# Kernel optimization log

Measured on AMD Instinct MI355X. Metric: run time of the kernel, lower is better.

The kernel has to match this reference:

```python
"""Hybrid decoder trunk: DEPTH interleaved layers cycling HGRN2 -> RG-LRU -> mLSTM token mixers.

Each layer (pre-RMSNorm, plain residual adds):
  x += 0.5 * SwiGLU_1(rms(x))            macaron first half-step FFN
  x += Mixer_{layer mod 3}(rms(x))       causal token mixer (A: HGRN2, B: RG-LRU, C: mLSTM)
  x += CrossAttn(rms(x), rms(mem))       4-head attention into 256 memory tokens
  x += 0.5 * SwiGLU_2(rms(x))            macaron second half-step FFN
followed by one final RMSNorm.

Inputs: x (BATCH, SEQ, D_MODEL) float32, mem (BATCH, 256, D_MODEL) float32, plus weights.
Output: (BATCH, SEQ, D_MODEL).
"""
import jax, jax.numpy as jnp
from jax import lax

D_MODEL = 2048
BATCH = 4
SEQ = 2048
DEPTH = 4

N_MEM = 256
N_MIXERS = 3
EPS = 1e-6
D_FF = ((8 * D_MODEL // 3 + 127) // 128) * 128

HG_HEAD = 128
HG_HEADS = D_MODEL // HG_HEAD
HG_WIDTH = HG_HEADS * HG_HEAD
HG_CHUNK = 64
F_FLOOR = 1e-12

LRU_WIDTH = D_MODEL
LRU_BLOCKS = 8
LRU_BLOCK = LRU_WIDTH // LRU_BLOCKS
CONV_W = 4
LRU_C = 8.0

ML_HEADS = 8
ML_DQK = D_MODEL // (2 * ML_HEADS)
ML_DV = D_MODEL // ML_HEADS
ML_HQK = ML_HEADS * ML_DQK
ML_HV = ML_HEADS * ML_DV
ML_IN = 2 * ML_HQK + 2 * ML_HV + 2 * ML_HEADS
ML_SPLITS = (ML_HQK, 2 * ML_HQK, 2 * ML_HQK + ML_HV, 2 * ML_HQK + 2 * ML_HV, 2 * ML_HQK + 2 * ML_HV + ML_HEADS)
ML_CHUNK = 64
GATE_CAP = 15.0
NEG_BIG = -1e30

XA_HEADS = 4
XA_HEAD = D_MODEL // XA_HEADS

N_A = (DEPTH + N_MIXERS - 1) // N_MIXERS
N_B = (DEPTH + N_MIXERS - 2) // N_MIXERS
N_C = DEPTH // N_MIXERS


def rmsnorm(x, g):
    xf = x.astype(jnp.float32)
    y = xf * lax.rsqrt(jnp.mean(xf * xf, axis=-1, keepdims=True) + EPS)
    return (y * g.astype(jnp.float32)).astype(x.dtype)


def head_rmsnorm(h, g):
    hf = h.astype(jnp.float32)
    return hf * lax.rsqrt(jnp.mean(hf * hf, axis=-1, keepdims=True) + EPS) * g.astype(jnp.float32)


def swiglu(x, w_gu, w_down):
    gate, up = jnp.split(x @ w_gu, 2, axis=-1)
    return (jax.nn.silu(gate) * up) @ w_down


def _chunk(t, n_chunks, heads, d):
    b = t.shape[0]
    return t.reshape(b, n_chunks, -1, heads, d).transpose(1, 0, 3, 2, 4)


def _chunk_gate(t, n_chunks, heads):
    b = t.shape[0]
    return t.reshape(b, n_chunks, -1, heads).transpose(1, 0, 3, 2)


def _unchunk(t):
    n, b, h, c, d = t.shape
    return t.transpose(1, 0, 3, 2, 4).reshape(b, n * c, h, d)


def hgrn2_mixer(x, w_in, g_norm, w_out, lb):
    """HGRN2: S_t = diag(f_t) S_{t-1} + (1-f_t) i_t^T, o_t = S_t^T q_t, chunkwise."""
    bsz, seq, _ = x.shape
    n = seq // HG_CHUNK
    proj = (x @ w_in).astype(jnp.float32)
    q, f_pre, v, g = jnp.split(proj, 4, axis=-1)
    q = jax.nn.silu(q)
    f = lb + (1.0 - lb) * jax.nn.sigmoid(f_pre)
    log_f = jnp.log(jnp.maximum(f, F_FLOOR))
    k = (1.0 - lb) * jax.nn.sigmoid(-f_pre)
    qc, kc, vc, lfc = (_chunk(t, n, HG_HEADS, HG_HEAD) for t in (q, k, v, log_f))
    causal = jnp.tril(jnp.ones((HG_CHUNK, HG_CHUNK), dtype=bool))[:, :, None]

    def step(state, inp):
        q_c, k_c, v_c, lf_c = inp
        b = jnp.cumsum(lf_c, axis=2)
        diff = b[:, :, :, None, :] - b[:, :, None, :, :]
        decay = jnp.where(causal, jnp.exp(jnp.where(causal, diff, 0.0)), 0.0)
        scores = jnp.einsum('bhtd,bhsd,bhtsd->bhts', q_c, k_c, decay)
        o = (jnp.einsum('bhts,bhsv->bhtv', scores, v_c)
             + jnp.einsum('bhtd,bhdv->bhtv', q_c * jnp.exp(b), state))
        b_last = b[:, :, -1:, :]
        new_state = (jnp.exp(b_last[:, :, 0, :])[..., None] * state
                     + jnp.einsum('bhsd,bhsv->bhdv', k_c * jnp.exp(b_last - b), v_c))
        return new_state, o

    s0 = jnp.zeros((bsz, HG_HEADS, HG_HEAD, HG_HEAD), jnp.float32)
    _, o = lax.scan(step, s0, (qc, kc, vc, lfc))
    o = head_rmsnorm(_unchunk(o), g_norm).reshape(bsz, seq, HG_WIDTH) * jax.nn.silu(g)
    return o.astype(x.dtype) @ w_out


def _lin_combine(left, right):
    a_l, b_l = left
    a_r, b_r = right
    return a_l * a_r, a_r * b_l + b_r


def rglru_mixer(x, w_in, conv_w, conv_b, w_a, b_a, w_x, b_x, lam, w_out):
    """Griffin recurrent block: gelu branch * RG-LRU(conv4(linear branch))."""
    bsz, seq, _ = x.shape
    gate_branch, u = jnp.split(x @ w_in, 2, axis=-1)
    u = lax.conv_general_dilated(u, conv_w[:, None, :], window_strides=(1,),
                                 padding=[(CONV_W - 1, 0)],
                                 dimension_numbers=('NWC', 'WIO', 'NWC'),
                                 feature_group_count=LRU_WIDTH) + conv_b
    u = u.astype(jnp.float32)
    ub = u.reshape(bsz, seq, LRU_BLOCKS, LRU_BLOCK)
    r = jax.nn.sigmoid(jnp.einsum('bsnc,ncd->bsnd', ub, w_a.astype(jnp.float32)).reshape(bsz, seq, LRU_WIDTH)
                       + b_a.astype(jnp.float32))
    i = jax.nn.sigmoid(jnp.einsum('bsnc,ncd->bsnd', ub, w_x.astype(jnp.float32)).reshape(bsz, seq, LRU_WIDTH)
                       + b_x.astype(jnp.float32))
    log_a = -LRU_C * r * jax.nn.softplus(-lam.astype(jnp.float32))
    a = jnp.exp(log_a)
    inp = jnp.sqrt(jnp.maximum(-jnp.expm1(2.0 * log_a), 0.0)) * (i * u)
    _, h = lax.associative_scan(_lin_combine, (a, inp), axis=1)
    y = jax.nn.gelu(gate_branch.astype(jnp.float32)) * h
    return y.astype(x.dtype) @ w_out


def _softcap(t):
    return GATE_CAP * jnp.tanh(t / GATE_CAP)


def mlstm_mixer(x, w_in, b_if, g_norm, w_out):
    """mLSTM matrix memory with exp input gate, sigmoid forget gate, max stabiliser; chunkwise."""
    bsz, seq, _ = x.shape
    n = seq // ML_CHUNK
    proj = (x @ w_in).astype(jnp.float32)
    q, k, v, o, ig, fg = jnp.split(proj, ML_SPLITS, axis=-1)
    b_if = b_if.astype(jnp.float32)
    ig = _softcap(ig + b_if[0])
    log_f = jax.nn.log_sigmoid(_softcap(fg + b_if[1]))
    k = k * (ML_DQK ** -0.5)
    qc = _chunk(q, n, ML_HEADS, ML_DQK)
    kc = _chunk(k, n, ML_HEADS, ML_DQK)
    vc = _chunk(v, n, ML_HEADS, ML_DV)
    igc = _chunk_gate(ig, n, ML_HEADS)
    lfc = _chunk_gate(log_f, n, ML_HEADS)
    causal = jnp.tril(jnp.ones((ML_CHUNK, ML_CHUNK), dtype=bool))

    def step(carry, inp):
        c_st, n_st, m_st = carry
        q_c, k_c, v_c, i_c, lf_c = inp
        b = jnp.cumsum(lf_c, axis=-1)
        d_mat = jnp.where(causal, b[..., :, None] - b[..., None, :] + i_c[..., None, :], NEG_BIG)
        inter = b + m_st[..., None]
        m_t = jnp.maximum(inter, jnp.max(d_mat, axis=-1))
        w_intra = jnp.where(causal, jnp.exp(jnp.minimum(d_mat - m_t[..., None], 0.0)), 0.0)
        w_inter = jnp.exp(inter - m_t)
        qk = jnp.einsum('bhtd,bhsd->bhts', q_c, k_c) * w_intra
        num = (jnp.einsum('bhts,bhsv->bhtv', qk, v_c)
               + w_inter[..., None] * jnp.einsum('bhtd,bhdv->bhtv', q_c, c_st))
        den = jnp.sum(qk, axis=-1) + w_inter * jnp.einsum('bhtd,bhd->bht', q_c, n_st)
        h = num / jnp.maximum(jnp.abs(den), jnp.exp(-m_t))[..., None]
        g = b[..., -1]
        upd = g[..., None] - b + i_c
        m_new = jnp.maximum(g + m_st, jnp.max(upd, axis=-1))
        w_upd = jnp.exp(upd - m_new[..., None])
        decay = jnp.exp(g + m_st - m_new)
        c_new = decay[..., None, None] * c_st + jnp.einsum('bhs,bhsd,bhsv->bhdv', w_upd, k_c, v_c)
        n_new = decay[..., None] * n_st + jnp.einsum('bhs,bhsd->bhd', w_upd, k_c)
        return (c_new, n_new, m_new), h

    carry0 = (jnp.zeros((bsz, ML_HEADS, ML_DQK, ML_DV), jnp.float32),
              jnp.zeros((bsz, ML_HEADS, ML_DQK), jnp.float32),
              jnp.zeros((bsz, ML_HEADS), jnp.float32))
    _, h = lax.scan(step, carry0, (qc, kc, vc, igc, lfc))
    h = head_rmsnorm(_unchunk(h), g_norm).reshape(bsz, seq, ML_HV) * jax.nn.sigmoid(o)
    return h.astype(x.dtype) @ w_out


def mem_cross_attention(x, mem_n, w_q, w_kv, w_o):
    bsz, seq, _ = x.shape
    q = (x @ w_q).reshape(bsz, seq, XA_HEADS, XA_HEAD)
    k, v = jnp.split(mem_n @ w_kv, 2, axis=-1)
    k = k.reshape(bsz, -1, XA_HEADS, XA_HEAD)
    v = v.reshape(bsz, -1, XA_HEADS, XA_HEAD)
    s = jnp.einsum('bshd,bmhd->bhsm', q, k).astype(jnp.float32) * (XA_HEAD ** -0.5)
    p = jax.nn.softmax(s, axis=-1).astype(v.dtype)
    o = jnp.einsum('bhsm,bmhd->bshd', p, v).reshape(bsz, seq, D_MODEL)
    return o @ w_o


def setup_inputs(seed: int = 0) -> dict:
    key = jax.random.key(seed)
    ks = iter(jax.random.split(key, 40))

    def nrm(shape, scale):
        return jax.random.normal(next(ks), shape, jnp.float32) * scale

    x = nrm((BATCH, SEQ, D_MODEL), 1.0)
    mem = nrm((BATCH, N_MEM, D_MODEL), 1.0)
    mem_norm_g = 1.0 + nrm((D_MODEL,), 0.02)
    norm_g = 1.0 + nrm((DEPTH, 4, D_MODEL), 0.02)
    final_norm_g = 1.0 + nrm((D_MODEL,), 0.02)
    ffn_w_gu = nrm((DEPTH, 2, D_MODEL, 2 * D_FF), D_MODEL ** -0.5)
    ffn_w_down = nrm((DEPTH, 2, D_FF, D_MODEL), D_FF ** -0.5)
    xa_w_q = nrm((DEPTH, D_MODEL, D_MODEL), D_MODEL ** -0.5)
    xa_w_kv = nrm((DEPTH, D_MODEL, 2 * D_MODEL), D_MODEL ** -0.5)
    xa_w_o = nrm((DEPTH, D_MODEL, D_MODEL), D_MODEL ** -0.5)
    hg_lb_param = nrm((DEPTH, HG_WIDTH), 0.1)
    hg_w_in = nrm((N_A, D_MODEL, 4 * HG_WIDTH), D_MODEL ** -0.5)
    hg_g_norm = 1.0 + nrm((N_A, HG_HEAD), 0.02)
    hg_w_out = nrm((N_A, HG_WIDTH, D_MODEL), HG_WIDTH ** -0.5)
    lru_w_in = nrm((N_B, D_MODEL, 2 * LRU_WIDTH), D_MODEL ** -0.5)
    lru_conv_w = nrm((N_B, CONV_W, LRU_WIDTH), CONV_W ** -0.5)
    lru_conv_b = nrm((N_B, LRU_WIDTH), 0.01)
    lru_w_a = nrm((N_B, LRU_BLOCKS, LRU_BLOCK, LRU_BLOCK), LRU_BLOCK ** -0.5)
    lru_b_a = nrm((N_B, LRU_WIDTH), 0.01)
    lru_w_x = nrm((N_B, LRU_BLOCKS, LRU_BLOCK, LRU_BLOCK), LRU_BLOCK ** -0.5)
    lru_b_x = nrm((N_B, LRU_WIDTH), 0.01)
    a0 = jax.random.uniform(next(ks), (N_B, LRU_WIDTH), jnp.float32, minval=0.9, maxval=0.999)
    lru_lambda = jnp.log(a0) - jnp.log1p(-a0)
    lru_w_out = nrm((N_B, LRU_WIDTH, D_MODEL), LRU_WIDTH ** -0.5)
    ml_w_in = nrm((N_C, D_MODEL, ML_IN), D_MODEL ** -0.5)
    ig_bias = nrm((N_C, ML_HEADS), 0.1)
    fg_bias = jnp.linspace(3.0, 6.0, ML_HEADS, dtype=jnp.float32)[None, :] + nrm((N_C, ML_HEADS), 0.1)
    ml_b_if = jnp.stack([ig_bias, fg_bias], axis=1)
    ml_g_norm = 1.0 + nrm((N_C, ML_DV), 0.02)
    ml_w_out = nrm((N_C, ML_HV, D_MODEL), ML_HV ** -0.5)
    return {
        "x": x, "mem": mem, "mem_norm_g": mem_norm_g, "norm_g": norm_g, "final_norm_g": final_norm_g,
        "ffn_w_gu": ffn_w_gu, "ffn_w_down": ffn_w_down,
        "xa_w_q": xa_w_q, "xa_w_kv": xa_w_kv, "xa_w_o": xa_w_o,
        "hg_lb_param": hg_lb_param, "hg_w_in": hg_w_in, "hg_g_norm": hg_g_norm, "hg_w_out": hg_w_out,
        "lru_w_in": lru_w_in, "lru_conv_w": lru_conv_w, "lru_conv_b": lru_conv_b,
        "lru_w_a": lru_w_a, "lru_b_a": lru_b_a, "lru_w_x": lru_w_x, "lru_b_x": lru_b_x,
        "lru_lambda": lru_lambda, "lru_w_out": lru_w_out,
        "ml_w_in": ml_w_in, "ml_b_if": ml_b_if, "ml_g_norm": ml_g_norm, "ml_w_out": ml_w_out,
    }


def reference(x, mem, mem_norm_g, norm_g, final_norm_g, ffn_w_gu, ffn_w_down,
              xa_w_q, xa_w_kv, xa_w_o,
              hg_lb_param, hg_w_in, hg_g_norm, hg_w_out,
              lru_w_in, lru_conv_w, lru_conv_b, lru_w_a, lru_b_a, lru_w_x, lru_b_x, lru_lambda, lru_w_out,
              ml_w_in, ml_b_if, ml_g_norm, ml_w_out):
    mem_n = rmsnorm(mem, mem_norm_g)
    lb_p = jax.nn.softmax(hg_lb_param.astype(jnp.float32), axis=0)
    lb_all = jnp.cumsum(lb_p, axis=0) - lb_p[0]

    for layer in range(DEPTH):
        kind = layer % N_MIXERS
        idx = layer // N_MIXERS
        x = x + 0.5 * swiglu(rmsnorm(x, norm_g[layer, 0]), ffn_w_gu[layer, 0], ffn_w_down[layer, 0])
        h = rmsnorm(x, norm_g[layer, 1])
        if kind == 0:
            h = hgrn2_mixer(h, hg_w_in[idx], hg_g_norm[idx], hg_w_out[idx], lb_all[layer])
        elif kind == 1:
            h = rglru_mixer(h, lru_w_in[idx], lru_conv_w[idx], lru_conv_b[idx], lru_w_a[idx], lru_b_a[idx],
                            lru_w_x[idx], lru_b_x[idx], lru_lambda[idx], lru_w_out[idx])
        else:
            h = mlstm_mixer(h, ml_w_in[idx], ml_b_if[idx], ml_g_norm[idx], ml_w_out[idx])
        x = x + h
        x = x + mem_cross_attention(rmsnorm(x, norm_g[layer, 2]), mem_n,
                                    xa_w_q[layer], xa_w_kv[layer], xa_w_o[layer])
        x = x + 0.5 * swiglu(rmsnorm(x, norm_g[layer, 3]), ffn_w_gu[layer, 1], ffn_w_down[layer, 1])
    return rmsnorm(x, final_norm_g)
```

## Files before the change

kernel.hip:

```cpp
#include <hip/hip_runtime.h>
#include <cstdio>
#include <cstdint>

#ifndef X_F32
#define X_F32 0
#endif
#ifndef MK_ONE_LAUNCH
#define MK_ONE_LAUNCH 1
#endif

#define LAS __attribute__((address_space(3)))
typedef unsigned short bf16;
typedef short bf16x8 __attribute__((ext_vector_type(8)));
typedef float f32x4 __attribute__((ext_vector_type(4)));
typedef float f32x2 __attribute__((ext_vector_type(2)));
typedef unsigned u32x4 __attribute__((ext_vector_type(4)));
typedef unsigned u32x2 __attribute__((ext_vector_type(2)));

constexpr int BATCH = 4, SEQ = 2048, D = 2048, DEPTH = 4, M = BATCH * SEQ;
constexpr int NMEM = 256, MMEM = BATCH * NMEM;
constexpr int DFF = 5504, NGU = 2 * DFF;
constexpr int HG_H = 16, HG_D = 128;
constexpr int ML_H = 8, ML_DQK = 128, ML_DV = 256, ML_IN = 6160, ML_PROJ = 6144;
constexpr int XA_H = 4, XA_D = 512;
constexpr float EPS = 1e-6f;
constexpr int LDS_BYTES = 147456;
constexpr int CTRL = LDS_BYTES - 512;

__device__ __forceinline__ unsigned pk2(float lo, float hi) { unsigned r; asm volatile("v_cvt_pk_bf16_f32 %0, %1, %2" : "=v"(r) : "v"(lo), "v"(hi)); return r; }
__device__ __forceinline__ float bflo(unsigned w) { return __uint_as_float(w << 16); }
__device__ __forceinline__ float bfhi(unsigned w) { return __uint_as_float(w & 0xffff0000u); }
__device__ __forceinline__ float sigmoidf_(float x) { return __builtin_amdgcn_rcpf(1.0f + __expf(-x)); }
__device__ __forceinline__ float siluf_(float x) { return x * sigmoidf_(x); }
__device__ __forceinline__ float gelu_tanh_(float x) { const float u = 0.7978845608028654f * (x + 0.044715f * x * x * x); const float t = 1.0f - 2.0f * __builtin_amdgcn_rcpf(__expf(2.0f * u) + 1.0f); return 0.5f * x * (1.0f + t); }
__device__ __forceinline__ float wave_sum(float v) {
#pragma unroll
    for (int o = 1; o < 64; o <<= 1) v += __shfl_xor(v, o);
    return v;
}
__device__ __forceinline__ float wave_max(float v) {
#pragma unroll
    for (int o = 1; o < 64; o <<= 1) v = fmaxf(v, __shfl_xor(v, o));
    return v;
}

__device__ __forceinline__ int lds_ld_i32(LAS unsigned char* p) { return __builtin_amdgcn_readfirstlane(*(volatile LAS int*)p); }
__device__ __forceinline__ const char* lds_ld_ptr(LAS unsigned char* p) { const unsigned lo = __builtin_amdgcn_readfirstlane(*(volatile LAS unsigned*)p), hi = __builtin_amdgcn_readfirstlane(*(volatile LAS unsigned*)(p + 4)); return (const char*)(((unsigned long long)hi << 32) | lo); }

namespace pg8 {
constexpr int BM = 256, BK = 64, HALF = 128, HTB = HALF * BK * 2, STAGE_BYTES = 8 * HTB, NXCD = 8, WGM = 8;
__host__ __device__ __forceinline__ int lds_byte(int r, int c) { const int st = (r >> 4) * 2 + (c >> 5), rr = r & 15, cc = c & 31, ob = rr * 64 + cc * 2; return st * 1024 + (ob ^ (((ob >> 9) & 1) << 5)); }
__host__ __device__ __forceinline__ void stage_rc(int b, int& R, int& C) { const int st = b / 1024, sb = b % 1024, swz = sb ^ (((sb >> 9) & 1) << 5); R = (st >> 1) * 16 + swz / 64; C = (st & 1) * 32 + (swz % 64) / 2; }
__host__ __device__ __forceinline__ int perm32(int rho) { const int n = rho >> 4, i = rho & 15; return 8 * (i >> 2) + 4 * n + (i & 3); }

struct Unit { int pm, pn, z; };

template <int LDA, int LDB, int MROWS, int NCOLS, int ZSHIFT = 30, int AZ = 0, int BPMSHIFT = 30, unsigned BPMSTRIDE = 0>
struct PlainSched {
    static constexpr int nM = MROWS / BM, nN = NCOLS / BM, nwg = nM * nN; static constexpr unsigned a_tile = BM * LDA * 2, b_tile = BM * LDB * 2;
    LAS unsigned char* lds; int gsub = 0, coff = 0;
    __device__ void init(LAS unsigned char* lds_, const void* A_, const void* B_) { lds = lds_;
        *(volatile LAS unsigned long long*)(lds + CTRL + 304) = (unsigned long long)A_; *(volatile LAS unsigned long long*)(lds + CTRL + 312) = (unsigned long long)B_; __syncthreads(); }
    __device__ bool next(int i, Unit& u) const {
        const int G = gsub > 0 ? gsub : lds_ld_i32(lds + CTRL + 52), c = lds_ld_i32(lds + CTRL + 48) - coff;
        const int L = i * G + c; if (L >= nwg) return false;
        int wgid = L; { constexpr int q = nwg / NXCD, r = nwg % NXCD; const int xcd = wgid % NXCD, off = wgid / NXCD; wgid = (xcd < r ? xcd * (q + 1) : r * (q + 1) + (xcd - r) * q) + off; }
        constexpr int nig = WGM * nN; const int gid = wgid / nig, fm = gid * WGM, gsz = (nM - fm) < WGM ? (nM - fm) : WGM;
        u.pm = fm + ((wgid % nig) % gsz); u.pn = (wgid % nig) / gsz; u.z = u.pn >> ZSHIFT; return true;
    }
    __device__ __forceinline__ const char* a_ptr(const Unit& u) const { return lds_ld_ptr(lds + CTRL + 304) + (size_t)((unsigned)u.pm * a_tile) + (size_t)((unsigned)u.z * (unsigned)AZ); }
    __device__ __forceinline__ const char* b_ptr(const Unit& u) const { return lds_ld_ptr(lds + CTRL + 312) + (size_t)((unsigned)u.pn * b_tile) + (size_t)((unsigned)(u.pm >> BPMSHIFT) * BPMSTRIDE); }
};
struct BatchSched {
    LAS unsigned char* lds; unsigned a_b, a_h, a_pm, b_b, b_h, b_pn; int nM, nN, nwg;
    __device__ void init(LAS unsigned char* lds_, const void* A_, const void* B_) { lds = lds_;
        *(volatile LAS unsigned long long*)(lds + CTRL + 304) = (unsigned long long)A_; *(volatile LAS unsigned long long*)(lds + CTRL + 312) = (unsigned long long)B_; __syncthreads(); }
    __device__ bool next(int i, Unit& u) const {
        const int G = lds_ld_i32(lds + CTRL + 52), c = lds_ld_i32(lds + CTRL + 48);
        const int L = i * G + c; if (L >= nwg) return false;
        const int per = nM * nN, z = L / per, r = L % per; u.pm = r % nM; u.pn = r / nM; u.z = z;
        return true;
    }
    __device__ __forceinline__ const char* a_ptr(const Unit& u) const { return lds_ld_ptr(lds + CTRL + 304) + (size_t)((unsigned)(u.z >> 2) * a_b) + (size_t)((unsigned)(u.z & 3) * a_h) + (size_t)((unsigned)u.pm * a_pm); }
    __device__ __forceinline__ const char* b_ptr(const Unit& u) const { return lds_ld_ptr(lds + CTRL + 312) + (size_t)((unsigned)(u.z >> 2) * b_b) + (size_t)((unsigned)(u.z & 3) * b_h) + (size_t)((unsigned)u.pn * b_pn); }
};

typedef f32x4 Acc[2][2][4][2];

__device__ __forceinline__ void load_rstd(const float* SSQ, int row0, float (&rs)[2][4]) {
#pragma unroll
    for (int ai = 0; ai < 2; ++ai)
#pragma unroll
        for (int m = 0; m < 4; ++m) { const float* p = SSQ + (size_t)(row0 + ai * HALF + m * 16) * 8; const f32x4 a = *(const f32x4*)p, b = *(const f32x4*)(p + 4);
            rs[ai][m] = 1.0f / sqrtf((((a[0] + a[1]) + (a[2] + a[3])) + ((b[0] + b[1]) + (b[2] + b[3]))) * (1.0f / D) + EPS); }
}
struct EpiBf16P {
    static constexpr bool PERM = true;
    bf16* O; int ldc; size_t zb, zh; float scale; const float* SSQ; int cgrp = 0; size_t cgs = 0;
    __device__ __forceinline__ void operator()(const Acc& acc, const Unit& u, int wr, int wc, int fr, int fq) const {
        bf16* base = O + (size_t)(u.z >> 2) * zb + (size_t)(u.z & 3) * zh; int pnl = u.pn;
        if (cgrp > 0) { base += (size_t)(u.pn / cgrp) * cgs; pnl = u.pn % cgrp; }
        const int row0 = u.pm * BM + wr * 64 + fr, col0 = pnl * BM + wc * 32 + 8 * fq;
        float rs[2][4];
        if (SSQ) load_rstd(SSQ, row0, rs); else {
#pragma unroll
            for (int ai = 0; ai < 2; ++ai)
#pragma unroll
                for (int m = 0; m < 4; ++m) rs[ai][m] = 1.0f; }
#pragma unroll
        for (int ai = 0; ai < 2; ++ai)
#pragma unroll
            for (int m = 0; m < 4; ++m) { bf16* rowp = base + (size_t)(row0 + ai * HALF + m * 16) * ldc + col0; const float sc = scale * rs[ai][m];
#pragma unroll
                for (int bj = 0; bj < 2; ++bj) { const f32x4 v0 = acc[ai][bj][m][0] * sc, v1 = acc[ai][bj][m][1] * sc;
                    u32x4 w; w.x = pk2(v0[0], v0[1]); w.y = pk2(v0[2], v0[3]); w.z = pk2(v1[0], v1[1]); w.w = pk2(v1[2], v1[3]);
                    *(u32x4*)(rowp + bj * HALF) = w; } }
    }
};
struct EpiMlIn {
    static constexpr bool PERM = true;
    bf16* PB; float* GATES; const float* SSQ;
    __device__ __forceinline__ void operator()(const Acc& acc, const Unit& u, int wr, int wc, int fr, int fq) const {
        const int row0 = u.pm * BM + wr * 64 + fr, col0 = u.pn * BM + wc * 32 + 8 * fq;
        float rs[2][4]; load_rstd(SSQ, row0, rs);
        if (u.pn < 24) {
#pragma unroll
            for (int ai = 0; ai < 2; ++ai)
#pragma unroll
                for (int m = 0; m < 4; ++m) { bf16* rowp = PB + (size_t)(row0 + ai * HALF + m * 16) * ML_PROJ + col0; const float sc = rs[ai][m];
#pragma unroll
                    for (int bj = 0; bj < 2; ++bj) { const f32x4 v0 = acc[ai][bj][m][0] * sc, v1 = acc[ai][bj][m][1] * sc;
                        u32x4 w; w.x = pk2(v0[0], v0[1]); w.y = pk2(v0[2], v0[3]); w.z = pk2(v1[0], v1[1]); w.w = pk2(v1[2], v1[3]);
                        *(u32x4*)(rowp + bj * HALF) = w; } }
        } else if (wc == 0 && fq < 2) {
#pragma unroll
            for (int ai = 0; ai < 2; ++ai)
#pragma unroll
                for (int m = 0; m < 4; ++m) { float* gp = GATES + (size_t)(row0 + ai * HALF + m * 16) * 16 + 8 * fq; const float sc = rs[ai][m];
                    *(f32x4*)gp = acc[ai][0][m][0] * sc; *(f32x4*)(gp + 4) = acc[ai][0][m][1] * sc; }
        }
    }
};
struct EpiSwiGLU {
    static constexpr bool PERM = true;
    bf16* O; const float* SSQ;
    __device__ __forceinline__ void operator()(const Acc& acc, const Unit& u, int wr, int wc, int fr, int fq) const {
        const int row0 = u.pm * BM + wr * 64 + fr, col0 = u.pn * HALF + wc * 32 + 8 * fq;
        float rs[2][4]; load_rstd(SSQ, row0, rs);
#pragma unroll
        for (int ai = 0; ai < 2; ++ai)
#pragma unroll
            for (int m = 0; m < 4; ++m) { bf16* p = O + (size_t)(row0 + ai * HALF + m * 16) * DFF + col0; const float sc = rs[ai][m];
                const f32x4 g0 = acc[ai][0][m][0] * sc, g1 = acc[ai][0][m][1] * sc, u0 = acc[ai][1][m][0] * sc, u1 = acc[ai][1][m][1] * sc;
                u32x4 w; w.x = pk2(siluf_(g0[0]) * u0[0], siluf_(g0[1]) * u0[1]); w.y = pk2(siluf_(g0[2]) * u0[2], siluf_(g0[3]) * u0[3]);
                w.z = pk2(siluf_(g1[0]) * u1[0], siluf_(g1[1]) * u1[1]); w.w = pk2(siluf_(g1[2]) * u1[2], siluf_(g1[3]) * u1[3]);
                *(u32x4*)p = w; }
    }
};
template <bool XF32> struct EpiResidT {
    static constexpr bool PERM = true;
    const float* Xin; float* Xout; bf16* XB; float* SSQ; float scale; LAS unsigned char* lds; int tid;
    __device__ __forceinline__ void operator()(const Acc& acc, const Unit& u, int wr, int wc, int fr, int fq) const {
        typedef __attribute__((address_space(1))) const f32x4 gcf4; typedef __attribute__((address_space(1))) f32x4 gf4; typedef __attribute__((address_space(1))) u32x4 gu4;
        typedef __attribute__((address_space(1))) const float gcf; typedef __attribute__((address_space(1))) float gf; typedef __attribute__((address_space(1))) bf16 gb;
        gcf* xin = (gcf*)Xin; gf* xout = (gf*)Xout; gb* xb = (gb*)XB;
        const int row0 = u.pm * BM + wr * 64 + fr, col0 = u.pn * BM + wc * 32 + 8 * fq;
        LAS float* red = (LAS float*)(lds + STAGE_BYTES);
#pragma unroll
        for (int ai = 0; ai < 2; ++ai)
#pragma unroll
            for (int m = 0; m < 4; ++m) { const unsigned off = (unsigned)(row0 + ai * HALF + m * 16) * (unsigned)D + (unsigned)col0; float ss = 0.f;
#pragma unroll
                for (int bj = 0; bj < 2; ++bj) { const unsigned o = off + bj * HALF; f32x4 x0, x1;
                    if constexpr (XF32) { x0 = *(gcf4*)(xin + o); x1 = *(gcf4*)(xin + o + 4); }
                    else { const u32x4 w = *(const gu4*)(xb + o); x0 = (f32x4){bflo(w.x), bfhi(w.x), bflo(w.y), bfhi(w.y)}; x1 = (f32x4){bflo(w.z), bfhi(w.z), bflo(w.w), bfhi(w.w)}; }
                    x0 += acc[ai][bj][m][0] * scale; x1 += acc[ai][bj][m][1] * scale;
                    if constexpr (XF32) { *(gf4*)(xout + o) = x0; *(gf4*)(xout + o + 4) = x1; }
                    u32x4 w; w.x = pk2(x0[0], x0[1]); w.y = pk2(x0[2], x0[3]); w.z = pk2(x1[0], x1[1]); w.w = pk2(x1[2], x1[3]); *(gu4*)(xb + o) = w;
                    ss += ((x0[0] * x0[0] + x0[1] * x0[1]) + (x0[2] * x0[2] + x0[3] * x0[3])) + ((x1[0] * x1[0] + x1[1] * x1[1]) + (x1[2] * x1[2] + x1[3] * x1[3]));
                    asm volatile("" ::: "memory"); }
                ss += __shfl_xor(ss, 16); ss += __shfl_xor(ss, 32);
                if (fq == 0) red[(ai * HALF + wr * 64 + m * 16 + fr) * 4 + wc] = ss; }
        asm volatile("s_waitcnt lgkmcnt(0)" ::: "memory"); __builtin_amdgcn_s_barrier(); asm volatile("" ::: "memory");
        if (tid < 256) { const f32x4 r = *(const LAS f32x4*)(red + tid * 4); SSQ[(size_t)(u.pm * BM + tid) * 8 + u.pn] = (r[0] + r[1]) + (r[2] + r[3]); }
        asm volatile("s_waitcnt lgkmcnt(0)" ::: "memory"); __builtin_amdgcn_s_barrier(); asm volatile("" ::: "memory");
    }
};
typedef EpiResidT<(X_F32 != 0)> EpiResid;
struct EpiHgIn {
    static constexpr bool PERM = true;
    bf16* P0; float* LF; const float* lb; const float* SSQ;
    __device__ __forceinline__ void operator()(const Acc& acc, const Unit& u, int wr, int wc, int fr, int fq) const {
        const int grp = u.pn >> 3; const int row0 = u.pm * BM + wr * 64 + fr, col0 = (u.pn & 7) * BM + wc * 32 + 8 * fq;
        float rs[2][4]; load_rstd(SSQ, row0, rs);
        if (grp == 1) {
#pragma unroll
            for (int bj = 0; bj < 2; ++bj) {
                const f32x4 l0 = *(const f32x4*)(lb + col0 + bj * HALF), l1 = *(const f32x4*)(lb + col0 + bj * HALF + 4);
                const float lbv[8] = {l0[0], l0[1], l0[2], l0[3], l1[0], l1[1], l1[2], l1[3]};
#pragma unroll
                for (int ai = 0; ai < 2; ++ai)
#pragma unroll
                    for (int m = 0; m < 4; ++m) { const size_t o = (size_t)(row0 + ai * HALF + m * 16) * D + col0 + bj * HALF;
                        const f32x4 v0 = acc[ai][bj][m][0] * rs[ai][m], v1 = acc[ai][bj][m][1] * rs[ai][m];
                        const float a[8] = {v0[0], v0[1], v0[2], v0[3], v1[0], v1[1], v1[2], v1[3]};
                        float lf[8];
#pragma unroll
                        for (int j = 0; j < 8; ++j) { const float e = __expf(-a[j]); const float sg = __builtin_amdgcn_rcpf(1.0f + e); const float om = 1.0f - lbv[j];
                            const float f = lbv[j] + om * sg; lf[j] = __logf(fmaxf(f, 1e-12f)); }
                        *(f32x4*)(LF + o) = (f32x4){lf[0], lf[1], lf[2], lf[3]}; *(f32x4*)(LF + o + 4) = (f32x4){lf[4], lf[5], lf[6], lf[7]};
                        asm volatile("" ::: "memory"); }
            }
        } else {
            bf16* dst = P0 + (size_t)grp * M * D;
#pragma unroll
            for (int ai = 0; ai < 2; ++ai)
#pragma unroll
                for (int m = 0; m < 4; ++m) { const size_t ro = (size_t)(row0 + ai * HALF + m * 16) * D + col0;
#pragma unroll
                    for (int bj = 0; bj < 2; ++bj) { const f32x4 v0 = acc[ai][bj][m][0] * rs[ai][m], v1 = acc[ai][bj][m][1] * rs[ai][m];
                        float a[8] = {v0[0], v0[1], v0[2], v0[3], v1[0], v1[1], v1[2], v1[3]};
                        if (grp != 2) {
#pragma unroll
                            for (int j = 0; j < 8; ++j) a[j] = siluf_(a[j]); }
                        u32x4 w; w.x = pk2(a[0], a[1]); w.y = pk2(a[2], a[3]); w.z = pk2(a[4], a[5]); w.w = pk2(a[6], a[7]);
                        *(u32x4*)(dst + ro + bj * HALF) = w; }
                    asm volatile("" ::: "memory"); }
        }
    }
};
struct EpiLruIn {
    static constexpr bool PERM = true;
    bf16* GBR; float* UR; const float* SSQ;
    __device__ __forceinline__ void operator()(const Acc& acc, const Unit& u, int wr, int wc, int fr, int fq) const {
        const int grp = u.pn >> 3; const int row0 = u.pm * BM + wr * 64 + fr, col0 = (u.pn & 7) * BM + wc * 32 + 8 * fq;
        float rs[2][4]; load_rstd(SSQ, row0, rs);
#pragma unroll
        for (int ai = 0; ai < 2; ++ai)
#pragma unroll
            for (int m = 0; m < 4; ++m) { const size_t ro = (size_t)(row0 + ai * HALF + m * 16) * D + col0;
#pragma unroll
                for (int bj = 0; bj < 2; ++bj) { const f32x4 v0 = acc[ai][bj][m][0] * rs[ai][m], v1 = acc[ai][bj][m][1] * rs[ai][m]; const size_t o = ro + bj * HALF;
                    if (grp == 0) { u32x4 w; w.x = pk2(gelu_tanh_(v0[0]), gelu_tanh_(v0[1])); w.y = pk2(gelu_tanh_(v0[2]), gelu_tanh_(v0[3])); w.z = pk2(gelu_tanh_(v1[0]), gelu_tanh_(v1[1])); w.w = pk2(gelu_tanh_(v1[2]), gelu_tanh_(v1[3]));
                        *(u32x4*)(GBR + o) = w; }
                    else { *(f32x4*)(UR + o) = v0; *(f32x4*)(UR + o + 4) = v1; } } }
    }
};
struct EpiLruGate {
    static constexpr bool PERM = false;
    const float* UC; const float* ba; const float* bx; const float* c8; float* AA; float* INP;
    __device__ __forceinline__ void operator()(const Acc& acc, const Unit& u, int wr, int wc, int fr, int fq) const {
        const int row0 = u.pm * BM + wr * 64 + fr, ch0 = u.z * 256 + (u.pn & 1) * HALF + wc * 32 + 4 * fq;
#pragma unroll
        for (int n = 0; n < 2; ++n) { const int ch = ch0 + 16 * n;
            const f32x4 vba = *(const f32x4*)(ba + ch), vbx = *(const f32x4*)(bx + ch), vc8 = *(const f32x4*)(c8 + ch);
#pragma unroll
            for (int ai = 0; ai < 2; ++ai)
#pragma unroll
                for (int m = 0; m < 4; ++m) { const size_t o = (size_t)(row0 + ai * HALF + m * 16) * D + ch;
                    const f32x4 uu = *(const f32x4*)(UC + o); const f32x4 pa = acc[ai][0][m][n] + vba, px = acc[ai][1][m][n] + vbx;
                    f32x4 av, iv;
#pragma unroll
                    for (int j = 0; j < 4; ++j) { const float r = sigmoidf_(pa[j]), ig = sigmoidf_(px[j]); const float la = -vc8[j] * r; const float a = __expf(la);
                        const float mult = sqrtf(fmaxf(-expm1f(2.0f * la), 0.0f)); av[j] = a; iv[j] = mult * (ig * uu[j]); }
                    *(f32x4*)(AA + o) = av; *(f32x4*)(INP + o) = iv; asm volatile("" ::: "memory"); } }
    }
};
struct EpiF32Z {
    static constexpr bool PERM = false;
    float* S; float scale;
    __device__ __forceinline__ void operator()(const Acc& acc, const Unit& u, int wr, int wc, int fr, int fq) const {
        float* base = S + (size_t)u.z * SEQ * NMEM; const int row0 = u.pm * BM + wr * 64 + fr, col0 = wc * 32 + 4 * fq;
#pragma unroll
        for (int ai = 0; ai < 2; ++ai)
#pragma unroll
            for (int m = 0; m < 4; ++m) { float* rowp = base + (size_t)(row0 + ai * HALF + m * 16) * NMEM + col0;
#pragma unroll
                for (int bj = 0; bj < 2; ++bj)
#pragma unroll
                    for (int n = 0; n < 2; ++n) *(f32x4*)(rowp + bj * HALF + n * 16) = acc[ai][bj][m][n] * scale; }
    }
};

struct GtSched { const char* Kall; const char* Wq; int G, c, L0, L1;
    __device__ bool next(int i, Unit& u) const { const int L = L0 + i * G + c; if (c < 0 || L >= L1) return false; u.pm = 0; u.pn = L & 7; u.z = L >> 3; return true; }
    __device__ __forceinline__ const char* a_ptr(const Unit& u) const { const int l = u.z >> 4, b = (u.z >> 2) & 3, h = u.z & 3; return Kall + ((size_t)b * NMEM * 4 * D + (size_t)l * D + h * XA_D) * 2; }
    __device__ __forceinline__ const char* b_ptr(const Unit& u) const { const int l = u.z >> 4, h = u.z & 3; return Wq + ((size_t)l * D * D + (size_t)u.pn * 256 * D + h * XA_D) * 2; }
};
struct UtSched { const char* Wo; const char* Vall; int G, c, L0, L1;
    __device__ bool next(int i, Unit& u) const { const int L = L0 + i * G + c; if (c < 0 || L >= L1) return false; u.pm = L & 7; u.pn = 0; u.z = L >> 3; return true; }
    __device__ __forceinline__ const char* a_ptr(const Unit& u) const { const int l = u.z >> 4, h = u.z & 3; return Wo + ((size_t)l * D * D + (size_t)u.pm * 256 * D + h * XA_D) * 2; }
    __device__ __forceinline__ const char* b_ptr(const Unit& u) const { const int l = u.z >> 4, b = (u.z >> 2) & 3, h = u.z & 3; return Vall + ((size_t)b * NMEM * 4 * D + (size_t)l * D + h * XA_D) * 2; }
};
struct ScSched { const char* XBp; const char* GTl; int G, c;
    __device__ bool next(int i, Unit& u) const { const int L = i * G + c; if (L >= 16 * 8) return false; u.pm = L & 7; u.pn = 0; u.z = L >> 3; return true; }
    __device__ __forceinline__ const char* a_ptr(const Unit& u) const { return XBp + ((size_t)(u.z >> 2) * SEQ + (size_t)u.pm * 256) * D * 2; }
    __device__ __forceinline__ const char* b_ptr(const Unit& u) const { return GTl + (size_t)u.z * NMEM * D * 2; }
};
struct OneSched {
    const char* A; const char* B; Unit u0;
    __device__ bool next(int i, Unit& u) const { if (i > 0) return false; u = u0; return true; }
    __device__ __forceinline__ const char* a_ptr(const Unit&) const { return A; }
    __device__ __forceinline__ const char* b_ptr(const Unit&) const { return B; }
};
struct EpiSoftmax {
    static constexpr bool PERM = true;
    bf16* Pall; float scale0; LAS unsigned char* lds; const float* SSQ;
    __device__ __forceinline__ void operator()(const Acc& acc, const Unit& u, int wr, int wc, int fr, int fq) const {
        LAS float* rmax = (LAS float*)(lds + STAGE_BYTES); LAS float* rsum = rmax + 1024;
        const int growb = (u.z >> 2) * SEQ + u.pm * BM; bf16* P = Pall + (size_t)growb * (4 * NMEM) + (u.z & 3) * NMEM;
        float rs[2][4]; load_rstd(SSQ, growb + wr * 64 + fr, rs);
        float mx[2][4];
#pragma unroll
        for (int ai = 0; ai < 2; ++ai)
#pragma unroll
            for (int m = 0; m < 4; ++m) { float v = -3.0e38f;
#pragma unroll
                for (int bj = 0; bj < 2; ++bj)
#pragma unroll
                    for (int n = 0; n < 2; ++n) { const f32x4 a = acc[ai][bj][m][n]; v = fmaxf(v, fmaxf(fmaxf(a[0], a[1]), fmaxf(a[2], a[3]))); }
                v = fmaxf(v, __shfl_xor(v, 16)); v = fmaxf(v, __shfl_xor(v, 32));
                if (fq == 0) rmax[(ai * HALF + wr * 64 + m * 16 + fr) * 4 + wc] = v; }
        asm volatile("s_waitcnt lgkmcnt(0)" ::: "memory"); __builtin_amdgcn_s_barrier(); asm volatile("" ::: "memory");
#pragma unroll
        for (int ai = 0; ai < 2; ++ai)
#pragma unroll
            for (int m = 0; m < 4; ++m) { const int rl = ai * HALF + wr * 64 + m * 16 + fr; const f32x4 r = *(const LAS f32x4*)(rmax + rl * 4); const float mxa = fmaxf(fmaxf(r[0], r[1]), fmaxf(r[2], r[3])); mx[ai][m] = mxa; const float scale = scale0 * rs[ai][m];
                float s = 0.f;
#pragma unroll
                for (int bj = 0; bj < 2; ++bj)
#pragma unroll
                    for (int n = 0; n < 2; ++n) { const f32x4 a = acc[ai][bj][m][n]; s += (__expf((a[0] - mxa) * scale) + __expf((a[1] - mxa) * scale)) + (__expf((a[2] - mxa) * scale) + __expf((a[3] - mxa) * scale)); }
                s += __shfl_xor(s, 16); s += __shfl_xor(s, 32);
                if (fq == 0) rsum[rl * 4 + wc] = s; }
        asm volatile("s_waitcnt lgkmcnt(0)" ::: "memory"); __builtin_amdgcn_s_barrier(); asm volatile("" ::: "memory");
#pragma unroll
        for (int ai = 0; ai < 2; ++ai)
#pragma unroll
            for (int m = 0; m < 4; ++m) { const int rl = ai * HALF + wr * 64 + m * 16 + fr; const f32x4 r = *(const LAS f32x4*)(rsum + rl * 4); const float inv = 1.0f / ((r[0] + r[1]) + (r[2] + r[3])); const float mxa = mx[ai][m]; const float scale = scale0 * rs[ai][m];
                bf16* rowp = P + (size_t)rl * (4 * NMEM) + wc * 32 + 8 * fq;
#pragma unroll
                for (int bj = 0; bj < 2; ++bj) { const f32x4 a0 = acc[ai][bj][m][0], a1 = acc[ai][bj][m][1];
                    u32x4 w; w.x = pk2(__expf((a0[0] - mxa) * scale) * inv, __expf((a0[1] - mxa) * scale) * inv); w.y = pk2(__expf((a0[2] - mxa) * scale) * inv, __expf((a0[3] - mxa) * scale) * inv);
                    w.z = pk2(__expf((a1[0] - mxa) * scale) * inv, __expf((a1[1] - mxa) * scale) * inv); w.w = pk2(__expf((a1[2] - mxa) * scale) * inv, __expf((a1[3] - mxa) * scale) * inv);
                    *(u32x4*)(rowp + bj * HALF) = w; } }
        asm volatile("s_waitcnt lgkmcnt(0)" ::: "memory"); __builtin_amdgcn_s_barrier(); asm volatile("" ::: "memory");
    }
};

template <class Epi, class Sched, class MkEpi, bool ALIGN_EPI = true, bool SP2 = true>
__device__ __forceinline__ void gemm_phase_(LAS unsigned char* lds, const int tid, const int lda, const int ldb, const int K, const Sched& S, const MkEpi& mk) {
    const int wid = __builtin_amdgcn_readfirstlane(tid >> 6), lane = tid & 63, wr = wid >> 2, wc = wid & 3, fr = lane & 15, fq = lane >> 4;
    int nt = K / BK; asm volatile("" : "+s"(nt));
    unsigned voffA[2], voffB[2];
#pragma unroll
    for (int i = 0; i < 2; ++i) { int R, C; stage_rc(tid * 16 + i * 8192, R, C); const int Rb = Epi::PERM ? ((R & ~31) + perm32(R & 31)) : R;
        voffA[i] = (unsigned)(R * lda + C) * 2u; voffB[i] = (unsigned)(Rb * ldb + C) * 2u; }
    constexpr unsigned kstep = BK * 2;
    const unsigned hstepA = (unsigned)(HALF * lda * 2), hstepB = (unsigned)(HALF * ldb * 2);
    const unsigned ldsw = (unsigned)wid * 1024u;
    const int aoff = lds_byte(wr * 64 + fr, fq * 8), boff = lds_byte(wc * 32 + fr, fq * 8);
#define PG8_SA(b, h) (((b) * 2 + (h)) * HTB)
#define PG8_SB(b, h) ((4 + (b) * 2 + (h)) * HTB)
#define PG8_STAGE(bufoff, gbase, voff) do { _Pragma("unroll") for (int _i = 0; _i < 2; ++_i) \
        __builtin_amdgcn_global_load_lds((const unsigned*)((const char*)(gbase) + (voff)[_i]), (LAS unsigned*)(lds + (bufoff) + ldsw + _i * 8192), 16, 0, 0); } while (0)
#define PG8_LDA(dst, b, h) do { _Pragma("unroll") for (int m = 0; m < 4; ++m) _Pragma("unroll") for (int k = 0; k < 2; ++k) dst[m][k] = *(const LAS bf16x8*)(lds + PG8_SA(b, h) + aoff + m * 2048 + k * 1024); } while (0)
#define PG8_LDB(dst, b, h) do { _Pragma("unroll") for (int n = 0; n < 2; ++n) _Pragma("unroll") for (int k = 0; k < 2; ++k) dst[n][k] = *(const LAS bf16x8*)(lds + PG8_SB(b, h) + boff + n * 2048 + k * 1024); } while (0)
#define PG8_MMA(ai, bj, At, Bt) do { __builtin_amdgcn_s_setprio(1); _Pragma("unroll") for (int m = 0; m < 4; ++m) _Pragma("unroll") for (int n = 0; n < 2; ++n) _Pragma("unroll") for (int k = 0; k < 2; ++k) \
        acc[ai][bj][m][n] = __builtin_amdgcn_mfma_f32_16x16x32_bf16(Bt[n][k], At[m][k], acc[ai][bj][m][n], 0, 0, 0); __builtin_amdgcn_s_setprio(0); } while (0)
#define PG8_WAIT_V(n) asm volatile("s_waitcnt vmcnt(" #n ")" ::: "memory")
#define PG8_WAIT_L(n) asm volatile("s_waitcnt lgkmcnt(" #n ")" ::: "memory")
#define PG8_BAR __builtin_amdgcn_s_barrier()
#define PG8_SCHED __builtin_amdgcn_sched_barrier(0)
    Unit cur, nxt; int ui = 0;
    if (!S.next(0, cur)) return;
    f32x4 acc[2][2][4][2];
#pragma unroll
    for (int a = 0; a < 2; ++a)
#pragma unroll
        for (int b = 0; b < 2; ++b)
#pragma unroll
            for (int m = 0; m < 4; ++m)
#pragma unroll
                for (int n = 0; n < 2; ++n) acc[a][b][m][n] = (f32x4){0.f, 0.f, 0.f, 0.f};
    bf16x8 At[4][2], B0[2][2], B1[2][2];
    const char* cA = S.a_ptr(cur); const char* cB = S.b_ptr(cur);
    if constexpr (SP2) {
        PG8_STAGE(PG8_SB(0, 0), cB, voffB); PG8_STAGE(PG8_SB(0, 1), cB + hstepB, voffB); PG8_STAGE(PG8_SA(0, 0), cA, voffA); PG8_STAGE(PG8_SA(0, 1), cA + hstepA, voffA);
        if (wr == 1) PG8_BAR;
        PG8_WAIT_V(2); PG8_BAR;
        PG8_STAGE(PG8_SB(1, 0), cB + kstep, voffB); PG8_STAGE(PG8_SA(1, 0), cA + kstep, voffA); PG8_STAGE(PG8_SB(1, 1), cB + hstepB + kstep, voffB);
        PG8_WAIT_V(6); PG8_BAR;
    } else {
        PG8_STAGE(PG8_SB(0, 0), cB, voffB); PG8_STAGE(PG8_SA(0, 0), cA, voffA); PG8_STAGE(PG8_SB(0, 1), cB + hstepB, voffB); PG8_STAGE(PG8_SA(0, 1), cA + hstepA, voffA);
        if (wr == 1) PG8_BAR;
        PG8_WAIT_V(4); PG8_BAR;
        PG8_STAGE(PG8_SB(1, 0), cB + kstep, voffB); PG8_STAGE(PG8_SA(1, 0), cA + kstep, voffA); PG8_STAGE(PG8_SB(1, 1), cB + hstepB + kstep, voffB);
        PG8_WAIT_V(6); PG8_BAR;
    }
    for (;;) {
        const bool has_next = S.next(ui + 1, nxt);
        if (!has_next) nxt = cur;
        const char* nA = S.a_ptr(nxt); const char* nB = S.b_ptr(nxt);
        for (int t = 0; t < nt; t += 2) {
            const bool last = (t == nt - 2);
            const char* a1 = cA + (size_t)(t + 1) * kstep;
            const char* a2 = last ? nA : cA + (size_t)(t + 2) * kstep; const char* b2 = last ? nB : cB + (size_t)(t + 2) * kstep;
            const char* a3 = a2 + kstep; const char* b3 = b2 + kstep;
            if constexpr (SP2) {
            PG8_LDB(B0, 0, 0); PG8_LDB(B1, 0, 1); PG8_SCHED; PG8_LDA(At, 0, 0); PG8_STAGE(PG8_SA(1, 1), a1 + hstepA, voffA);
            PG8_WAIT_V(8); PG8_WAIT_L(0); PG8_BAR; PG8_MMA(0, 0, At, B0); PG8_MMA(0, 1, At, B1); PG8_BAR; PG8_SCHED;
            PG8_LDA(At, 0, 1); PG8_STAGE(PG8_SB(0, 0), b2, voffB); PG8_STAGE(PG8_SB(0, 1), b2 + hstepB, voffB); PG8_STAGE(PG8_SA(0, 0), a2, voffA);
            PG8_WAIT_V(8); PG8_WAIT_L(0); PG8_BAR; PG8_MMA(1, 0, At, B0); PG8_MMA(1, 1, At, B1); PG8_BAR; PG8_SCHED;
            PG8_LDB(B0, 1, 0); PG8_LDB(B1, 1, 1); PG8_SCHED; PG8_LDA(At, 1, 0); PG8_STAGE(PG8_SA(0, 1), a2 + hstepA, voffA);
            PG8_WAIT_V(8); PG8_WAIT_L(0); PG8_BAR; PG8_MMA(0, 0, At, B0); PG8_MMA(0, 1, At, B1); PG8_BAR; PG8_SCHED;
            PG8_LDA(At, 1, 1); PG8_STAGE(PG8_SB(1, 0), b3, voffB); PG8_STAGE(PG8_SB(1, 1), b3 + hstepB, voffB); PG8_STAGE(PG8_SA(1, 0), a3, voffA);
            PG8_WAIT_V(8); PG8_WAIT_L(0); PG8_BAR; PG8_MMA(1, 0, At, B0); PG8_MMA(1, 1, At, B1); PG8_BAR; PG8_SCHED;
            } else {
            PG8_LDB(B0, 0, 0); PG8_SCHED; PG8_LDA(At, 0, 0); PG8_STAGE(PG8_SA(1, 1), a1 + hstepA, voffA);
            PG8_WAIT_L(8); PG8_BAR; PG8_WAIT_L(0); PG8_MMA(0, 0, At, B0); PG8_BAR; PG8_SCHED;
            PG8_LDB(B1, 0, 1); PG8_STAGE(PG8_SB(0, 0), b2, voffB);
            PG8_BAR; PG8_WAIT_L(0); PG8_MMA(0, 1, At, B1); PG8_BAR;
            PG8_LDA(At, 0, 1); PG8_STAGE(PG8_SA(0, 0), a2, voffA);
            PG8_BAR; PG8_WAIT_L(0); PG8_MMA(1, 0, At, B0); PG8_BAR; PG8_SCHED;
            PG8_STAGE(PG8_SB(0, 1), b2 + hstepB, voffB);
            PG8_WAIT_V(6); PG8_BAR; PG8_MMA(1, 1, At, B1); PG8_BAR;
            PG8_LDB(B0, 1, 0); PG8_SCHED; PG8_LDA(At, 1, 0); PG8_STAGE(PG8_SA(0, 1), a2 + hstepA, voffA);
            PG8_WAIT_L(8); PG8_BAR; PG8_WAIT_L(0); PG8_MMA(0, 0, At, B0); PG8_BAR; PG8_SCHED;
            PG8_LDB(B1, 1, 1); PG8_STAGE(PG8_SB(1, 0), b3, voffB);
            PG8_BAR; PG8_WAIT_L(0); PG8_MMA(0, 1, At, B1); PG8_BAR;
            PG8_LDA(At, 1, 1); PG8_STAGE(PG8_SA(1, 0), a3, voffA);
            PG8_BAR; PG8_WAIT_L(0); PG8_MMA(1, 0, At, B0); PG8_BAR; PG8_SCHED;
            PG8_STAGE(PG8_SB(1, 1), b3 + hstepB, voffB);
            PG8_WAIT_V(6); PG8_BAR; PG8_MMA(1, 1, At, B1); PG8_BAR;
            }
        }
        if constexpr (ALIGN_EPI) { if (wr == 0) PG8_BAR; }
        { asm volatile("" ::: "memory"); const Epi E = mk(); E(acc, cur, wr, wc, fr, fq); }
        if (!has_next) break;
#pragma unroll
        for (int a = 0; a < 2; ++a)
#pragma unroll
            for (int b = 0; b < 2; ++b)
#pragma unroll
                for (int m = 0; m < 4; ++m)
#pragma unroll
                    for (int n = 0; n < 2; ++n) acc[a][b][m][n] = (f32x4){0.f, 0.f, 0.f, 0.f};
        cur = nxt; cA = nA; cB = nB; ++ui;
        if constexpr (ALIGN_EPI) { if (wr == 1) PG8_BAR; }
    }
    PG8_WAIT_V(0);
    if constexpr (!ALIGN_EPI) { if (wr == 0) PG8_BAR; }
    PG8_BAR;
#undef PG8_SA
#undef PG8_SB
#undef PG8_STAGE
#undef PG8_LDA
#undef PG8_LDB
#undef PG8_MMA
#undef PG8_WAIT_V
#undef PG8_WAIT_L
#undef PG8_BAR
#undef PG8_SCHED
}
template <class MkEpi, class Sched> __device__ __forceinline__ void gemm_phase(LAS unsigned char* lds, const int tid, const int lda, const int ldb, const int K, const Sched& S, const MkEpi& mk) {
    gemm_phase_<decltype(mk()), Sched, MkEpi>(lds, tid, lda, ldb, K, S, mk); }
}

#define XB_TMO      128
#define XB_XCNT(j)  (256  + 64 * (j))
#define XB_XSUB(j)  (1280 + 64 * (j))
#define XB_XGEN(j)  (2304 + 64 * (j))
#define XB_TOP      3328
#define XB_TOPGEN   3392
#define XCD_BAR_WORDS 3456
#define XB_SPIN_CAP (1u << 18)

__device__ __forceinline__ unsigned xb_ld(unsigned* p)              { return __hip_atomic_load(p, __ATOMIC_RELAXED, __HIP_MEMORY_SCOPE_AGENT); }
__device__ __forceinline__ unsigned xb_add(unsigned* p, unsigned v) { return __hip_atomic_fetch_add(p, v, __ATOMIC_RELAXED, __HIP_MEMORY_SCOPE_AGENT); }
__device__ __forceinline__ unsigned xb_xcc_id() { return (unsigned)__builtin_amdgcn_s_getreg((3 << 11) | 20) & 0xFu; }
#define XB_SPIN(cond, bar) do { unsigned _sp = 0; while (cond) { __builtin_amdgcn_s_sleep(1); \
    if ((++_sp & 255u) == 0u) { if (xb_ld(&(bar)[XB_TMO])) break; if (_sp > XB_SPIN_CAP) { atomicAdd(&(bar)[XB_TMO], 1u); break; } } } } while (0)

struct XcdBarrier { unsigned* bar; unsigned x; volatile LAS unsigned* st; };

__device__ __forceinline__ XcdBarrier xcd_barrier_post(unsigned* bar, volatile LAS unsigned* st) {
    XcdBarrier b; b.bar = bar; b.x = xb_xcc_id(); b.st = st;
    if (threadIdx.x == 0) (void)xb_add(&bar[XB_XCNT(b.x)], 1u);
    return b;
}
__device__ __forceinline__ void xcd_barrier_complete(unsigned* bar, unsigned x, unsigned& nloc, unsigned& nx, const unsigned G) {
    unsigned sum, cnt, mine, sp = 0u;
    for (;;) {
        sum = 0u; cnt = 0u; mine = 0u;
#pragma unroll
        for (unsigned j = 0; j < 16; ++j) { const unsigned c = xb_ld(&bar[XB_XCNT(j)]); sum += c; cnt += (c > 0u) ? 1u : 0u; mine = (j == x) ? c : mine; }
        if (sum == G) break;
        __builtin_amdgcn_s_sleep(1);
        if ((++sp & 255u) == 0u) { if (xb_ld(&bar[XB_TMO])) break; if (sp > XB_SPIN_CAP) { atomicAdd(&bar[XB_TMO], 1u); break; } }
    }
    nloc = mine > 0u ? mine : 1u; nx = cnt > 0u ? cnt : 1u;
}
__device__ __forceinline__ void xcd_barrier(const XcdBarrier& b, const int tid, const unsigned G) {
    asm volatile("s_waitcnt vmcnt(0)" ::: "memory");
    __syncthreads();
    if (tid == 0) {
        unsigned* bar = b.bar;
        __builtin_amdgcn_s_waitcnt(0);
        unsigned nloc = b.st[0], nx = b.st[1];
        if (nloc == 0u) { xcd_barrier_complete(bar, b.x, nloc, nx, G); b.st[0] = nloc; b.st[1] = nx; }
        const unsigned old = xb_add(&bar[XB_XSUB(b.x)], 1u);
        const unsigned gen = old / nloc;
        if (old + 1u == (gen + 1u) * nloc) {
            __builtin_amdgcn_fence(__ATOMIC_RELEASE, "agent");
            asm volatile("s_waitcnt vmcnt(0)" ::: "memory");
            const unsigned og = xb_add(&bar[XB_TOP], 1u);
            const unsigned tg = og / nx;
            if (og + 1u == (tg + 1u) * nx) xb_add(&bar[XB_TOPGEN], 1u);
            else XB_SPIN(xb_ld(&bar[XB_TOPGEN]) == tg, bar);
            __builtin_amdgcn_fence(__ATOMIC_ACQUIRE, "agent");
            xb_add(&bar[XB_XGEN(b.x)], 1u);
            asm volatile("s_waitcnt vmcnt(0)" ::: "memory");
        } else {
            XB_SPIN(xb_ld(&bar[XB_XGEN(b.x)]) == gen, bar);
            __builtin_amdgcn_fence(__ATOMIC_ACQUIRE, "agent");
            asm volatile("s_waitcnt vmcnt(0)" ::: "memory");
        }
    }
    __syncthreads();
}

constexpr size_t MiB = 1u << 20;
constexpr size_t SZ_MD_BF = (size_t)M * D * 2, SZ_MD_F = (size_t)M * D * 4;
constexpr size_t WS_CTL = 0, CTL_BYTES = 1 * MiB;
constexpr size_t WS_X    = WS_CTL + CTL_BYTES;
constexpr size_t WS_HB   = WS_X + SZ_MD_F;
constexpr size_t WS_ACT  = WS_HB + SZ_MD_BF;
constexpr size_t WS_P0   = WS_ACT + (size_t)M * DFF * 2;
constexpr size_t WS_P1   = WS_P0 + 192 * MiB;
constexpr size_t WS_YB   = WS_P1 + 3 * SZ_MD_F;
constexpr size_t WS_QB2  = WS_YB + SZ_MD_BF;
constexpr size_t WS_SC   = WS_QB2 + SZ_MD_BF;
constexpr size_t WS_PB   = WS_SC + (size_t)16 * SEQ * NMEM * 4;
constexpr size_t WS_OB   = WS_PB + (size_t)16 * SEQ * NMEM * 2;
constexpr size_t WS_KALL = WS_OB + SZ_MD_BF;
constexpr size_t WS_VT   = WS_KALL + (size_t)MMEM * 4 * D * 2;
constexpr size_t WS_MEMN = WS_VT + (size_t)MMEM * 4 * D * 2;
constexpr size_t WS_MISC = WS_MEMN + (size_t)MMEM * D * 2;
constexpr size_t MISC_LB = 0, MISC_C8 = 4 * 2048 * 4, MISC_SSQ = MISC_C8 + 2048 * 4, MISC_GATES = MISC_SSQ + (size_t)M * 8 * 4, MISC_MLWG = MISC_GATES + (size_t)M * 16 * 4, MISC_BYTES = 1 * MiB;
static_assert(MISC_MLWG + 16 * 2048 * 4 <= MISC_BYTES, "misc");
constexpr int ML_NPAD = 6400;
constexpr size_t SZ_WGU = (size_t)NGU * D * 2, SZ_WDN = (size_t)D * DFF * 2, SZ_WDD = (size_t)D * D * 2;
constexpr size_t WS_WGU  = WS_MISC + MISC_BYTES;
constexpr size_t WS_WDN  = WS_WGU + 8 * SZ_WGU;
constexpr size_t WS_WQ   = WS_WDN + 8 * SZ_WDN;
constexpr size_t WS_WO   = WS_WQ + 4 * SZ_WDD;
constexpr size_t WS_WK   = WS_WO + 4 * SZ_WDD;
constexpr size_t WS_WV   = WS_WK + 4 * SZ_WDD;
constexpr size_t WS_HGIN = WS_WV + 4 * SZ_WDD;
constexpr size_t WS_HGOUT = WS_HGIN + 2 * 4 * SZ_WDD;
constexpr size_t WS_LRUIN = WS_HGOUT + 2 * SZ_WDD;
constexpr size_t WS_LRUG = WS_LRUIN + 2 * SZ_WDD;
constexpr size_t WS_LRUOUT = WS_LRUG + (size_t)4096 * 256 * 2;
constexpr size_t WS_MLIN = WS_LRUOUT + SZ_WDD;
constexpr size_t WS_MLOUT = WS_MLIN + (size_t)ML_NPAD * D * 2;
constexpr size_t WS_GT   = WS_MLOUT + SZ_WDD;
constexpr size_t WS_UT   = WS_GT + (size_t)4 * 16 * NMEM * D * 2;
constexpr size_t WS_END  = WS_UT + (size_t)4 * 4 * D * 4 * NMEM * 2;

constexpr int NWAVES = 8, NT = NWAVES * 64;

struct Args {
    const float* in[27]; float* out; unsigned char* ws; int ph_lo, ph_hi;
};
enum { I_X = 0, I_MEM, I_MEMG, I_NORMG, I_FINALG, I_WGU, I_WDN, I_XAQ, I_XAKV, I_XAO, I_HGLB, I_HGIN, I_HGG, I_HGOUT,
       I_LRUIN, I_CONVW, I_CONVB, I_LRUWA, I_LRUBA, I_LRUWX, I_LRUBX, I_LRULAM, I_LRUOUT, I_MLIN, I_MLBIF, I_MLG, I_MLOUT };

struct Frame { LAS unsigned char* lds; int tid, lane, wave, G, bid, gw, NGW;
    template <class T> __device__ __forceinline__ T* ptr(int i) const { const u32x2 v = *(const LAS u32x2*)(lds + CTRL + 64 + 8 * i);
        const unsigned lo = __builtin_amdgcn_readfirstlane(v.x), hi = __builtin_amdgcn_readfirstlane(v.y); return (T*)(((unsigned long long)hi << 32) | lo); }
    __device__ __forceinline__ const float* in(int i) const { return ptr<const float>(i); }
    __device__ __forceinline__ float* out() const { return ptr<float>(27); }
    __device__ __forceinline__ unsigned char* ws() const { return ptr<unsigned char>(28); }
};
__device__ __forceinline__ unsigned hw_wave_key() { return (unsigned)__builtin_amdgcn_s_getreg((12 - 1) << 11 | 4) & 0xfffu; }

struct CvtJob { const float* W; bf16* WT; const float* gk; int K, ldw, nrows, off, gu, nvalid; };
__device__ __forceinline__ void convert_job_rt(const Frame& F, int& rot, const CvtJob& j, const int num0 = 0, const int num1 = 8) {
    const int nnb = j.nrows / 64, nkb = j.K / 64, nitems = nnb * nkb; const int cg = F.lane & 15, kg = F.lane >> 4;
    const int i0 = (nitems * num0) >> 3, i1 = (nitems * num1) >> 3, nrange = i1 - i0;
    int q = F.gw - rot; if (q < 0) q += F.NGW;
    for (; q < nrange; q += F.NGW) { const int it = i0 + q;
        const int kb = it / nnb, nb = it % nnb, k0 = kb * 64, n0 = nb * 64; int sc = j.off + n0;
        if (j.gu) { const int pn = n0 >> 8, r = n0 & 255; sc = (r >> 7) * DFF + 128 * pn + (r & 127); }
        const bool ok = (sc + 4 * cg + 3) < j.nvalid; const float* src = j.W + (size_t)(k0 + 16 * kg) * j.ldw + (ok ? sc + 4 * cg : 0);
        f32x4 v[16];
#pragma unroll
        for (int i = 0; i < 16; ++i) v[i] = __builtin_nontemporal_load((const f32x4*)(src + (size_t)i * j.ldw));
        if (j.gk) { const f32x4* gp = (const f32x4*)(j.gk + k0 + 16 * kg);
#pragma unroll
            for (int q = 0; q < 4; ++q) { const f32x4 g = gp[q]; v[4 * q] *= g[0]; v[4 * q + 1] *= g[1]; v[4 * q + 2] *= g[2]; v[4 * q + 3] *= g[3]; } }
        if (!ok) {
#pragma unroll
            for (int i = 0; i < 16; ++i) v[i] = (f32x4){0.f, 0.f, 0.f, 0.f}; }
#pragma unroll
        for (int c = 0; c < 4; ++c) { bf16* dst = j.WT + (size_t)(n0 + 4 * cg + c) * j.K + k0 + 16 * kg;
            u32x4 lo, hi; lo.x = pk2(v[0][c], v[1][c]); lo.y = pk2(v[2][c], v[3][c]); lo.z = pk2(v[4][c], v[5][c]); lo.w = pk2(v[6][c], v[7][c]);
            hi.x = pk2(v[8][c], v[9][c]); hi.y = pk2(v[10][c], v[11][c]); hi.z = pk2(v[12][c], v[13][c]); hi.w = pk2(v[14][c], v[15][c]);
            *(u32x4*)dst = lo; *(u32x4*)(dst + 8) = hi; }
    }
    rot = (rot + nrange) % F.NGW;
}
struct MapPlain { int off; __device__ int operator()(int nb) const { return off + 64 * nb; } };
struct MapGU { __device__ int operator()(int nb) const { const int n = 64 * nb, pn = n >> 8, r = n & 255; return (r >> 7) * DFF + 128 * pn + (r & 127); } };

__device__ __forceinline__ void x_to_stream(const Frame& F, const float* x, bf16* XB, float* SSQ) {
    for (int row = F.gw; row < M; row += F.NGW) {
        const f32x4* xr = (const f32x4*)(x + (size_t)row * D) + F.lane; u32x2* o8 = (u32x2*)(XB + (size_t)row * D) + F.lane; float ss = 0.f;
#pragma unroll
        for (int j = 0; j < 8; ++j) { const f32x4 v = xr[64 * j]; ss += (v[0] * v[0] + v[1] * v[1]) + (v[2] * v[2] + v[3] * v[3]); u32x2 w; w.x = pk2(v[0], v[1]); w.y = pk2(v[2], v[3]); o8[64 * j] = w; }
        ss = wave_sum(ss);
        if (F.lane < 8) SSQ[(size_t)row * 8 + F.lane] = F.lane == 0 ? ss : 0.f;
    }
}
__device__ __forceinline__ void ml_gates_rows(const Frame& F, const bf16* XB, const float* SSQ, const bf16* wg, float* gates) {
    if (F.wave >= 2) return;
    const int lr = F.lane & 15, lq = F.lane >> 4;
    for (int tile = F.wave * F.G + F.bid; tile < M / 16; tile += 2 * F.G) {
        const int row0 = tile * 16;
        const bf16* ap = XB + (size_t)(row0 + lr) * D + 8 * lq; const bf16* bp = wg + (size_t)lr * D + 8 * lq;
        f32x4 acc = {0.f, 0.f, 0.f, 0.f};
        for (int k0 = 0; k0 < D; k0 += 256) { bf16x8 a[8], b[8];
#pragma unroll
            for (int j = 0; j < 8; ++j) { a[j] = *(const bf16x8*)(ap + k0 + 32 * j); b[j] = *(const bf16x8*)(bp + k0 + 32 * j); }
#pragma unroll
            for (int j = 0; j < 8; ++j) acc = __builtin_amdgcn_mfma_f32_16x16x32_bf16(a[j], b[j], acc, 0, 0, 0); }
#pragma unroll
        for (int r = 0; r < 4; ++r) { const int row = row0 + 4 * lq + r; const f32x4 s0 = *(const f32x4*)(SSQ + (size_t)row * 8), s1 = *(const f32x4*)(SSQ + (size_t)row * 8 + 4);
            const float rstd = 1.0f / sqrtf((((s0[0] + s0[1]) + (s0[2] + s0[3])) + ((s1[0] + s1[1]) + (s1[2] + s1[3]))) * (1.0f / D) + EPS);
            gates[(size_t)row * 16 + lr] = acc[r] * rstd; }
    }
}
__device__ __forceinline__ void final_norm_bf(const Frame& F, const bf16* XB, const float* SSQ, const float* g, float* out) {
    for (int row = F.gw; row < M; row += F.NGW) {
        const f32x4 a = *(const f32x4*)(SSQ + (size_t)row * 8), b = *(const f32x4*)(SSQ + (size_t)row * 8 + 4);
        const float rstd = 1.0f / sqrtf((((a[0] + a[1]) + (a[2] + a[3])) + ((b[0] + b[1]) + (b[2] + b[3]))) * (1.0f / D) + EPS);
        const u32x2* xr = (const u32x2*)(XB + (size_t)row * D) + F.lane; f32x4* o = (f32x4*)(out + (size_t)row * D) + F.lane;
#pragma unroll
        for (int j = 0; j < 8; ++j) { const u32x2 w = xr[64 * j]; const f32x4 gg = ((const f32x4*)g)[F.lane + 64 * j]; o[64 * j] = (f32x4){bflo(w.x), bfhi(w.x), bflo(w.y), bfhi(w.y)} * rstd * gg; }
    }
}
template <bool GATES>
__device__ __forceinline__ void norm_rows(const Frame& F, const float* x, const float* g, bf16* out, int nrows, const float* wg, float* gates) {
    for (int row = F.gw; row < nrows; row += F.NGW) {
        const f32x4* xr = (const f32x4*)(x + (size_t)row * D) + F.lane;
        f32x4 v[8]; float ss = 0.f;
#pragma unroll
        for (int j = 0; j < 8; ++j) { v[j] = xr[64 * j]; ss += (v[j][0] * v[j][0] + v[j][1] * v[j][1]) + (v[j][2] * v[j][2] + v[j][3] * v[j][3]); }
        ss = wave_sum(ss);
        const float rstd = 1.0f / sqrtf(ss * (1.0f / D) + EPS);
        u32x2* o8 = (u32x2*)(out + (size_t)row * D) + F.lane;
#pragma unroll
        for (int j = 0; j < 8; ++j) { const f32x4 gg = ((const f32x4*)g)[F.lane + 64 * j]; v[j] = v[j] * rstd * gg; u32x2 w; w.x = pk2(v[j][0], v[j][1]); w.y = pk2(v[j][2], v[j][3]); o8[64 * j] = w; }
        if constexpr (GATES) {
            for (int c = 0; c < 16; ++c) { const f32x4* wr_ = (const f32x4*)(wg + (size_t)c * D) + F.lane; float s = 0.f;
#pragma unroll
                for (int j = 0; j < 8; ++j) { const f32x4 w4 = wr_[64 * j]; s += (v[j][0] * w4[0] + v[j][1] * w4[1]) + (v[j][2] * w4[2] + v[j][3] * w4[3]); }
                s = wave_sum(s); if (F.lane == 0) gates[(size_t)row * 16 + c] = s; }
        }
    }
}
__device__ __forceinline__ void final_norm(const Frame& F, const float* x, const float* g, float* out) {
    for (int row = F.gw; row < M; row += F.NGW) {
        const f32x4* xr = (const f32x4*)(x + (size_t)row * D) + F.lane;
        f32x4 v[8]; float ss = 0.f;
#pragma unroll
        for (int j = 0; j < 8; ++j) { v[j] = xr[64 * j]; ss += (v[j][0] * v[j][0] + v[j][1] * v[j][1]) + (v[j][2] * v[j][2] + v[j][3] * v[j][3]); }
        ss = wave_sum(ss);
        const float rstd = 1.0f / sqrtf(ss * (1.0f / D) + EPS);
        f32x4* o = (f32x4*)(out + (size_t)row * D) + F.lane;
#pragma unroll
        for (int j = 0; j < 8; ++j) { const f32x4 gg = ((const f32x4*)g)[F.lane + 64 * j]; o[64 * j] = v[j] * rstd * gg; }
    }
}

template <bool ML>
__device__ __forceinline__ void recur_phase(const Frame& F, const bf16* QB, const float* LF, const bf16* KB, const bf16* VB, const bf16* PB, const float* gates, const float* bif, float* OF) {
    constexpr int H = ML ? ML_H : HG_H, DV = ML ? ML_DV : HG_D, NVS = DV / 32, TB = 32;
    LAS float* AL = (LAS float*)F.lds; LAS float* KA = AL + TB * 128; LAS float* QQ = KA + TB * 128; LAS float* VV = QQ + TB * 128; LAS float* OO = VV + TB * 32;
    const int dg = F.lane & 15, vsub = F.lane >> 4, vloc = F.wave * 4 + vsub;
    for (int unit = F.bid; unit < BATCH * H * NVS; unit += F.G) {
        const int b = unit / (H * NVS), h = (unit / NVS) % H, vs = unit % NVS;
        float S[8], Nn[8];
#pragma unroll
        for (int i = 0; i < 8; ++i) { S[i] = 0.f; Nn[i] = 0.f; }
        float bi_ = 0.f, bf_ = 0.f; if constexpr (ML) { bi_ = bif[h]; bf_ = bif[8 + h]; }
        for (int t0 = 0; t0 < SEQ; t0 += TB) {
            __syncthreads();
            { const int t = F.tid >> 4, d8 = (F.tid & 15) * 8; const size_t row = (size_t)b * SEQ + t0 + t;
                float al[8], ka[8], qq[8];
                if constexpr (!ML) {
                    const f32x4 l0 = *(const f32x4*)(LF + row * D + h * 128 + d8), l1 = *(const f32x4*)(LF + row * D + h * 128 + d8 + 4);
                    const u32x4 kw = *(const u32x4*)(KB + row * D + h * 128 + d8), qw = *(const u32x4*)(QB + row * D + h * 128 + d8);
                    const float lf[8] = {l0[0], l0[1], l0[2], l0[3], l1[0], l1[1], l1[2], l1[3]};
#pragma unroll
                    for (int i = 0; i < 8; ++i) al[i] = __expf(lf[i]);
                    ka[0] = bflo(kw.x); ka[1] = bfhi(kw.x); ka[2] = bflo(kw.y); ka[3] = bfhi(kw.y); ka[4] = bflo(kw.z); ka[5] = bfhi(kw.z); ka[6] = bflo(kw.w); ka[7] = bfhi(kw.w);
                    qq[0] = bflo(qw.x); qq[1] = bfhi(qw.x); qq[2] = bflo(qw.y); qq[3] = bfhi(qw.y); qq[4] = bflo(qw.z); qq[5] = bfhi(qw.z); qq[6] = bflo(qw.w); qq[7] = bfhi(qw.w);
                } else {
                    const float fg = gates[row * 16 + 8 + h] + bf_, ig = gates[row * 16 + h] + bi_;
                    const float a_ = 1.0f / (1.0f + expf(-15.0f * tanhf(fg * (1.0f / 15.0f))));
                    const float ei = expf(15.0f * tanhf(ig * (1.0f / 15.0f))) * 0.08838834764831845f;
                    const u32x4 qw = *(const u32x4*)(PB + row * ML_PROJ + h * 128 + d8), kw = *(const u32x4*)(PB + row * ML_PROJ + 1024 + h * 128 + d8);
#pragma unroll
                    for (int i = 0; i < 8; ++i) al[i] = a_;
                    ka[0] = bflo(kw.x) * ei; ka[1] = bfhi(kw.x) * ei; ka[2] = bflo(kw.y) * ei; ka[3] = bfhi(kw.y) * ei; ka[4] = bflo(kw.z) * ei; ka[5] = bfhi(kw.z) * ei; ka[6] = bflo(kw.w) * ei; ka[7] = bfhi(kw.w) * ei;
                    qq[0] = bflo(qw.x); qq[1] = bfhi(qw.x); qq[2] = bflo(qw.y); qq[3] = bfhi(qw.y); qq[4] = bflo(qw.z); qq[5] = bfhi(qw.z); qq[6] = bflo(qw.w); qq[7] = bfhi(qw.w);
                }
                *(LAS f32x4*)(AL + t * 128 + d8) = (f32x4){al[0], al[1], al[2], al[3]}; *(LAS f32x4*)(AL + t * 128 + d8 + 4) = (f32x4){al[4], al[5], al[6], al[7]};
                *(LAS f32x4*)(KA + t * 128 + d8) = (f32x4){ka[0], ka[1], ka[2], ka[3]}; *(LAS f32x4*)(KA + t * 128 + d8 + 4) = (f32x4){ka[4], ka[5], ka[6], ka[7]};
                *(LAS f32x4*)(QQ + t * 128 + d8) = (f32x4){qq[0], qq[1], qq[2], qq[3]}; *(LAS f32x4*)(QQ + t * 128 + d8 + 4) = (f32x4){qq[4], qq[5], qq[6], qq[7]};
                if (F.tid < 256) { const int tv = F.tid >> 3, v4 = (F.tid & 7) * 4; const size_t rv = (size_t)b * SEQ + t0 + tv;
                    const u32x2 vw = ML ? *(const u32x2*)(PB + rv * ML_PROJ + 2048 + h * 256 + vs * 32 + v4) : *(const u32x2*)(VB + rv * D + h * 128 + vs * 32 + v4);
                    *(LAS f32x4*)(VV + tv * 32 + v4) = (f32x4){bflo(vw.x), bfhi(vw.x), bflo(vw.y), bfhi(vw.y)}; }
            }
            __syncthreads();
#pragma unroll 4
            for (int t = 0; t < TB; ++t) {
                const f32x4 a0 = *(const LAS f32x4*)(AL + t * 128 + dg * 8), a1 = *(const LAS f32x4*)(AL + t * 128 + dg * 8 + 4);
                const f32x4 k0 = *(const LAS f32x4*)(KA + t * 128 + dg * 8), k1 = *(const LAS f32x4*)(KA + t * 128 + dg * 8 + 4);
                const f32x4 q0 = *(const LAS f32x4*)(QQ + t * 128 + dg * 8), q1 = *(const LAS f32x4*)(QQ + t * 128 + dg * 8 + 4);
                const float vv = VV[t * 32 + vloc];
                const float al[8] = {a0[0], a0[1], a0[2], a0[3], a1[0], a1[1], a1[2], a1[3]}, ka[8] = {k0[0], k0[1], k0[2], k0[3], k1[0], k1[1], k1[2], k1[3]}, qq[8] = {q0[0], q0[1], q0[2], q0[3], q1[0], q1[1], q1[2], q1[3]};
                float po = 0.f, pd = 0.f;
#pragma unroll
                for (int i = 0; i < 8; ++i) { S[i] = al[i] * S[i] + ka[i] * vv; po += S[i] * qq[i]; if constexpr (ML) { Nn[i] = al[i] * Nn[i] + ka[i]; pd += Nn[i] * qq[i]; } }
#pragma unroll
                for (int o = 1; o < 16; o <<= 1) { po += __shfl_xor(po, o); if constexpr (ML) pd += __shfl_xor(pd, o); }
                if (dg == 0) { float r = po; if constexpr (ML) r = po / fmaxf(fabsf(pd), 1.0f); OO[t * 32 + vloc] = r; }
            }
            __syncthreads();
            if (F.tid < 256) { const int tv = F.tid >> 3, v4 = (F.tid & 7) * 4; const size_t rv = (size_t)b * SEQ + t0 + tv;
                *(f32x4*)(OF + rv * D + h * DV + vs * 32 + v4) = *(const LAS f32x4*)(OO + tv * 32 + v4); }
        }
    }
}
namespace ck {
constexpr int SK = 136, SS = 72;
constexpr int O_QH = 0, O_KH = O_QH + 64 * SK * 2, O_QE = O_KH + 160 * SK * 2, O_KET = O_QE + 64 * SK * 2, O_VT = O_KET + 128 * SS * 2, O_P = O_VT + 48 * SS * 2,
              O_SB = O_P + 64 * SS * 2, O_EBC = O_SB + 48 * SK * 2, O_TOT = O_EBC + 512, O_GT = O_TOT + 2048, O_END = O_GT + 2048 + 2 * 1280;
static_assert(O_END <= CTRL, "chunk LDS map");
__device__ __forceinline__ f32x4 mm(const LAS bf16* A, int sa, int ar, const LAS bf16* B, int sb, int br, int ksteps, f32x4 acc, int lane) {
    const int r = lane & 15, q8 = (lane >> 4) * 8;
    const LAS bf16* ap = A + (ar + r) * sa + q8; const LAS bf16* bp = B + (br + r) * sb + q8;
    for (int ks = 0; ks < ksteps; ++ks) { const bf16x8 a = *(const LAS bf16x8*)(ap + ks * 32), b = *(const LAS bf16x8*)(bp + ks * 32);
        acc = __builtin_amdgcn_mfma_f32_16x16x32_bf16(a, b, acc, 0, 0, 0); }
    return acc;
}
__device__ __forceinline__ bf16 f2bf(float x) { return (bf16)(pk2(x, x) & 0xffffu); }
__device__ __forceinline__ float bf2f(unsigned short x) { return __uint_as_float((unsigned)x << 16); }
__device__ __forceinline__ void tile_of(int tile, int& qi, int& kj) {
    qi = tile < 1 ? 0 : (tile < 3 ? 1 : (tile < 6 ? 2 : 3)); kj = tile - (qi * (qi + 1)) / 2; }

__device__ __forceinline__ void hg_chunk_phase(const Frame& F, const bf16* QB, const float* LF, const bf16* KB, const bf16* VB, float* OF) {
    LAS bf16* QH = (LAS bf16*)(F.lds + O_QH); LAS bf16* KH = (LAS bf16*)(F.lds + O_KH); LAS bf16* QE = (LAS bf16*)(F.lds + O_QE); LAS bf16* KET = (LAS bf16*)(F.lds + O_KET);
    LAS bf16* VT = (LAS bf16*)(F.lds + O_VT); LAS bf16* P = (LAS bf16*)(F.lds + O_P); LAS bf16* SB = (LAS bf16*)(F.lds + O_SB);
    LAS float* EBC = (LAS float*)(F.lds + O_EBC); LAS float* TOT = (LAS float*)(F.lds + O_TOT);
    const int tid = F.tid, lane = F.lane, w = F.wave, lq = lane >> 4, lr = lane & 15;
    const int g = w, i = g >> 1, d2 = 2 * lane, sv = tid >> 3, v4 = (tid & 7) * 4;
    for (int unit = F.bid; unit < 256; unit += F.G) {
        const int xk = unit >> 3, vs = xk & 3, gq = (xk >> 2) * 8 + (unit & 7); const int b = gq >> 4, h = gq & 15;
        __syncthreads();
        for (int e = tid; e < 64 * SS / 2; e += NT) ((LAS unsigned*)P)[e] = 0u;
        for (int e = tid; e < 48 * SK / 2; e += NT) ((LAS unsigned*)SB)[e] = 0u;
        f32x4 S0 = {0.f, 0.f, 0.f, 0.f}, S1 = {0.f, 0.f, 0.f, 0.f};
        f32x2 lfA[8], lfB[8]; unsigned qvA[8], qvB[8]; u32x2 vvA, vvB;
        const size_t colb = (size_t)h * 128 + d2, colv = (size_t)h * 128 + vs * 32 + v4;
        auto load = [&](f32x2 (&lf)[8], unsigned (&qv)[8], u32x2& vv, const int cc) { const size_t r0 = (size_t)b * SEQ + (size_t)cc * 64 + 8 * g;
#pragma unroll
            for (int tt = 0; tt < 8; ++tt) { lf[tt] = *(const f32x2*)(LF + (r0 + tt) * D + colb); qv[tt] = *(const unsigned*)(QB + (r0 + tt) * D + colb); }
            vv = *(const u32x2*)(VB + ((size_t)b * SEQ + (size_t)cc * 64 + sv) * D + colv); };
        load(lfA, qvA, vvA, 0); load(lfB, qvB, vvB, 1);
        auto step = [&](f32x2 (&lf)[8], unsigned (&qv)[8], u32x2& vv, const int c) {
            f32x2 loc[8]; { f32x2 run = {0.f, 0.f};
#pragma unroll
                for (int tt = 0; tt < 8; ++tt) { run += lf[tt]; loc[tt] = run; }
                *(LAS f32x2*)(TOT + g * 128 + d2) = run; }
            __syncthreads();
            { u32x2 s0, s1; s0.x = pk2(S0[0], S0[1]); s0.y = pk2(S0[2], S0[3]); s1.x = pk2(S1[0], S1[1]); s1.y = pk2(S1[2], S1[3]);
                *(LAS u32x2*)(SB + lr * SK + 16 * w + 4 * lq) = s0; *(LAS u32x2*)(SB + (16 + lr) * SK + 16 * w + 4 * lq) = s1; }
            f32x2 tg[8];
#pragma unroll
            for (int j = 0; j < 8; ++j) tg[j] = *(const LAS f32x2*)(TOT + j * 128 + d2);
            f32x2 Pf[4]; Pf[0] = (f32x2){0.f, 0.f}; Pf[1] = tg[0] + tg[1]; Pf[2] = Pf[1] + tg[2] + tg[3]; Pf[3] = Pf[2] + tg[4] + tg[5]; const f32x2 bC = Pf[3] + tg[6] + tg[7];
            const f32x2 Pi = i == 0 ? Pf[0] : (i == 1 ? Pf[1] : (i == 2 ? Pf[2] : Pf[3]));
            const f32x2 half = (g & 1) ? (g == 1 ? tg[0] : (g == 3 ? tg[2] : (g == 5 ? tg[4] : tg[6]))) : (f32x2){0.f, 0.f};
            const f32x2 eP = {__expf(Pi.x), __expf(Pi.y)}; const f32x2 eC = {__expf(bC.x - Pi.x), __expf(bC.y - Pi.y)};
            f32x2 fac[4];
#pragma unroll
            for (int ip = 0; ip < 4; ++ip) fac[ip] = (f32x2){__expf(Pf[ip].x - Pi.x), __expf(Pf[ip].y - Pi.y)};
            const int koff[4] = {0, 16, 48, 96};
            unsigned ke0[4], ke1[4];
#pragma unroll
            for (int tt = 0; tt < 8; ++tt) { const int t = 8 * g + tt; const f32x2 lo = loc[tt] + half;
                const float q0 = bflo(qv[tt]), q1 = bfhi(qv[tt]), k0 = 1.0f - __expf(lf[tt].x), k1 = 1.0f - __expf(lf[tt].y);
                const float e0 = __expf(fmaxf(lo.x, -80.f)), e1 = __expf(fmaxf(lo.y, -80.f));
                const float kr0 = k0 * __builtin_amdgcn_rcpf(e0), kr1 = k1 * __builtin_amdgcn_rcpf(e1);
                *(LAS unsigned*)(QH + t * SK + d2) = pk2(q0 * e0, q1 * e1); *(LAS unsigned*)(QE + t * SK + d2) = pk2(q0 * e0 * eP.x, q1 * e1 * eP.y);
#pragma unroll
                for (int ip = 0; ip < 4; ++ip) if (ip >= i) *(LAS unsigned*)(KH + (koff[ip] + t) * SK + d2) = pk2(kr0 * fac[ip].x, kr1 * fac[ip].y);
                const float c0 = kr0 * eC.x, c1 = kr1 * eC.y;
                if (tt & 1) { ke0[tt >> 1] = pk2(__uint_as_float(ke0[tt >> 1]), c0); ke1[tt >> 1] = pk2(__uint_as_float(ke1[tt >> 1]), c1); } else { ke0[tt >> 1] = __float_as_uint(c0); ke1[tt >> 1] = __float_as_uint(c1); } }
            *(LAS u32x4*)(KET + d2 * SS + 8 * g) = (u32x4){ke0[0], ke0[1], ke0[2], ke0[3]}; *(LAS u32x4*)(KET + (d2 + 1) * SS + 8 * g) = (u32x4){ke1[0], ke1[1], ke1[2], ke1[3]};
            if (g == 0) *(LAS f32x2*)(EBC + d2) = (f32x2){__expf(bC.x), __expf(bC.y)};
            VT[(v4 + 0) * SS + sv] = (bf16)(vv.x & 0xffffu); VT[(v4 + 1) * SS + sv] = (bf16)(vv.x >> 16); VT[(v4 + 2) * SS + sv] = (bf16)(vv.y & 0xffffu); VT[(v4 + 3) * SS + sv] = (bf16)(vv.y >> 16);
            if (c + 2 < SEQ / 64) load(lf, qv, vv, c + 2);
            __syncthreads();
            for (int tile = w; tile < 10; tile += 8) { int qi, kj; tile_of(tile, qi, kj);
                f32x4 acc = {0.f, 0.f, 0.f, 0.f}; acc = mm(QH, SK, 16 * qi, KH, SK, koff[qi] + 16 * kj, 4, acc, lane);
#pragma unroll
                for (int r = 0; r < 4; ++r) { const int tl = 4 * lq + r; const float val = (qi != kj || lr <= tl) ? acc[r] : 0.f; P[(16 * qi + tl) * SS + 16 * kj + lr] = f2bf(val); } }
            __syncthreads();
            { const int tq = w & 3, nv = w >> 2; f32x4 acc = {0.f, 0.f, 0.f, 0.f};
                acc = mm(P, SS, 16 * tq, VT, SS, 16 * nv, tq < 2 ? 1 : 2, acc, lane);
                acc = mm(QE, SK, 16 * tq, SB, SK, 16 * nv, 4, acc, lane);
                float* op = OF + ((size_t)b * SEQ + c * 64 + 16 * tq + 4 * lq) * D + h * 128 + vs * 32 + 16 * nv + lr;
#pragma unroll
                for (int r = 0; r < 4; ++r) op[(size_t)r * D] = acc[r]; }
            { f32x4 U0 = {0.f, 0.f, 0.f, 0.f}, U1 = {0.f, 0.f, 0.f, 0.f}; U0 = mm(KET, SS, 16 * w, VT, SS, 0, 2, U0, lane); U1 = mm(KET, SS, 16 * w, VT, SS, 16, 2, U1, lane);
                const f32x4 dec = *(const LAS f32x4*)(EBC + 16 * w + 4 * lq); S0 = S0 * dec + U0; S1 = S1 * dec + U1; }
        };
        for (int c = 0; c < SEQ / 64; c += 2) { step(lfA, qvA, vvA, c); step(lfB, qvB, vvB, c + 1); }
    }
}

__device__ __forceinline__ void ml_chunk_phase(const Frame& F, const bf16* PB, const float* gates, const float* bif, float* OF) {
    LAS bf16* QH = (LAS bf16*)(F.lds + O_QH); LAS bf16* KH = (LAS bf16*)(F.lds + O_KH); LAS bf16* KET = (LAS bf16*)(F.lds + O_KET);
    LAS bf16* VT = (LAS bf16*)(F.lds + O_VT); LAS bf16* P = (LAS bf16*)(F.lds + O_P); LAS bf16* SB = (LAS bf16*)(F.lds + O_SB);
    LAS float* GT0 = (LAS float*)(F.lds + O_GT + 2048);
    const int tid = F.tid, lane = F.lane, w = F.wave, lq = lane >> 4, lr = lane & 15;
    const int g = w, d2 = 2 * lane, sv = tid >> 3, v4 = (tid & 7) * 4;
    constexpr float S128 = 0.08838834764831845f;
    for (int unit = F.bid; unit < 256; unit += F.G) {
        const int xk = unit >> 3, vs = xk & 7, gq = (xk >> 3) * 8 + (unit & 7); const int b = gq >> 3, h = gq & 7;
        const float bi_ = bif[h], bf_ = bif[8 + h];
        __syncthreads();
        for (int e = tid; e < 64 * SS / 2; e += NT) ((LAS unsigned*)P)[e] = 0u;
        for (int e = tid; e < 48 * SK / 2; e += NT) ((LAS unsigned*)SB)[e] = 0u;
        for (int e = tid; e < 16 * SS; e += NT) VT[32 * SS + e] = (e < 64) ? (bf16)0x3F80u : (bf16)0u;
        f32x4 S0 = {0.f, 0.f, 0.f, 0.f}, S1 = {0.f, 0.f, 0.f, 0.f}, S2 = {0.f, 0.f, 0.f, 0.f};
        unsigned qvA[8], kvA[8], qvB[8], kvB[8]; u32x2 vvA, vvB; float giA = 0.f, gfA = 0.f, giB = 0.f, gfB = 0.f;
        const size_t colq = (size_t)h * 128 + d2, colv = (size_t)2048 + h * 256 + vs * 32 + v4;
        auto load = [&](unsigned (&qv)[8], unsigned (&kv)[8], u32x2& vv, float& gi, float& gf, const int cc) { const size_t r0 = (size_t)b * SEQ + (size_t)cc * 64 + 8 * g;
#pragma unroll
            for (int tt = 0; tt < 8; ++tt) { qv[tt] = *(const unsigned*)(PB + (r0 + tt) * ML_PROJ + colq); kv[tt] = *(const unsigned*)(PB + (r0 + tt) * ML_PROJ + 1024 + colq); }
            vv = *(const u32x2*)(PB + ((size_t)b * SEQ + (size_t)cc * 64 + sv) * ML_PROJ + colv);
            if (w == 0) { gi = gates[((size_t)b * SEQ + (size_t)cc * 64 + lane) * 16 + h]; gf = gates[((size_t)b * SEQ + (size_t)cc * 64 + lane) * 16 + 8 + h]; } };
        load(qvA, kvA, vvA, giA, gfA, 0); load(qvB, kvB, vvB, giB, gfB, 1);
        auto step = [&](unsigned (&qv)[8], unsigned (&kv)[8], u32x2& vv, float& gi, float& gf, const int c) {
            LAS float* BT = GT0 + (c & 1) * 320; LAS float* WI = BT + 64; LAS float* WK = WI + 64; LAS float* EB = WK + 64; LAS float* EC = EB + 64;
            if (w == 0) {
                const float it = 15.0f * tanhf((gi + bi_) * (1.0f / 15.0f)); const float y = 15.0f * tanhf((gf + bf_) * (1.0f / 15.0f));
                const float lfv = -(fmaxf(-y, 0.f) + log1pf(expf(-fabsf(y))));
                float bt = lfv;
#pragma unroll
                for (int o = 1; o < 64; o <<= 1) { const float up = __shfl_up(bt, o); if (lane >= o) bt += up; }
                const float bC = __shfl(bt, 63);
                BT[lane] = bt; WI[lane] = it - bt; WK[lane] = __expf(bC - bt + it) * S128; EB[lane] = __expf(bt); if (lane == 0) EC[0] = __expf(bC);
            }
            __syncthreads();
            { u32x2 s0, s1, s2; s0.x = pk2(S0[0], S0[1]); s0.y = pk2(S0[2], S0[3]); s1.x = pk2(S1[0], S1[1]); s1.y = pk2(S1[2], S1[3]); s2.x = pk2(S2[0], S2[1]); s2.y = pk2(S2[2], S2[3]);
                *(LAS u32x2*)(SB + lr * SK + 16 * w + 4 * lq) = s0; *(LAS u32x2*)(SB + (16 + lr) * SK + 16 * w + 4 * lq) = s1; *(LAS u32x2*)(SB + (32 + lr) * SK + 16 * w + 4 * lq) = s2; }
            { unsigned ke0[4], ke1[4];
#pragma unroll
                for (int tt = 0; tt < 8; ++tt) { const int t = 8 * g + tt; *(LAS unsigned*)(QH + t * SK + d2) = qv[tt]; *(LAS unsigned*)(KH + t * SK + d2) = kv[tt];
                    const float wk = WK[t]; const float c0 = bflo(kv[tt]) * wk, c1 = bfhi(kv[tt]) * wk;
                    if (tt & 1) { ke0[tt >> 1] = pk2(__uint_as_float(ke0[tt >> 1]), c0); ke1[tt >> 1] = pk2(__uint_as_float(ke1[tt >> 1]), c1); } else { ke0[tt >> 1] = __float_as_uint(c0); ke1[tt >> 1] = __float_as_uint(c1); } }
                *(LAS u32x4*)(KET + d2 * SS + 8 * g) = (u32x4){ke0[0], ke0[1], ke0[2], ke0[3]}; *(LAS u32x4*)(KET + (d2 + 1) * SS + 8 * g) = (u32x4){ke1[0], ke1[1], ke1[2], ke1[3]}; }
            VT[(v4 + 0) * SS + sv] = (bf16)(vv.x & 0xffffu); VT[(v4 + 1) * SS + sv] = (bf16)(vv.x >> 16); VT[(v4 + 2) * SS + sv] = (bf16)(vv.y & 0xffffu); VT[(v4 + 3) * SS + sv] = (bf16)(vv.y >> 16);
            if (c + 2 < SEQ / 64) load(qv, kv, vv, gi, gf, c + 2);
            __syncthreads();
            for (int tile = w; tile < 10; tile += 8) { int qi, kj; tile_of(tile, qi, kj);
                f32x4 acc = {0.f, 0.f, 0.f, 0.f}; acc = mm(QH, SK, 16 * qi, KH, SK, 16 * kj, 4, acc, lane);
                const float wis = WI[16 * kj + lr];
#pragma unroll
                for (int r = 0; r < 4; ++r) { const int tl = 4 * lq + r; const float wgt = __expf(BT[16 * qi + tl] + wis) * S128;
                    const float val = (qi != kj || lr <= tl) ? acc[r] * wgt : 0.f; P[(16 * qi + tl) * SS + 16 * kj + lr] = f2bf(val); } }
            __syncthreads();
            { const int tq = w & 3, nv = w >> 2, ksn = tq < 2 ? 1 : 2; f32x4 num = {0.f, 0.f, 0.f, 0.f}, den = num, qs = num, qn = num;
                num = mm(P, SS, 16 * tq, VT, SS, 16 * nv, ksn, num, lane); den = mm(P, SS, 16 * tq, VT, SS, 32, ksn, den, lane);
                qs = mm(QH, SK, 16 * tq, SB, SK, 16 * nv, 4, qs, lane); qn = mm(QH, SK, 16 * tq, SB, SK, 32, 4, qn, lane);
                const f32x4 eb = *(const LAS f32x4*)(EB + 16 * tq + 4 * lq);
                float* op = OF + ((size_t)b * SEQ + c * 64 + 16 * tq + 4 * lq) * D + h * 256 + vs * 32 + 16 * nv + lr;
#pragma unroll
                for (int r = 0; r < 4; ++r) { const float nm = num[r] + eb[r] * qs[r]; float dn = den[r] + eb[r] * qn[r]; dn = __shfl(dn, lane & 48);
                    op[(size_t)r * D] = nm / fmaxf(fabsf(dn), 1.0f); } }
            { f32x4 U0 = {0.f, 0.f, 0.f, 0.f}, U1 = U0, U2 = U0; U0 = mm(KET, SS, 16 * w, VT, SS, 0, 2, U0, lane); U1 = mm(KET, SS, 16 * w, VT, SS, 16, 2, U1, lane); U2 = mm(KET, SS, 16 * w, VT, SS, 32, 2, U2, lane);
                const float dec = EC[0]; S0 = S0 * dec + U0; S1 = S1 * dec + U1; S2 = S2 * dec + U2; }
        };
        for (int c = 0; c < SEQ / 64; c += 2) { step(qvA, kvA, vvA, giA, gfA, c); step(qvB, kvB, vvB, giB, gfB, c + 1); }
    }
}
}

template <bool ML>
__device__ __forceinline__ void headnorm_rows(const Frame& F, const float* OF, const float* gn, const bf16* gate, int ldg, bf16* Y) {
    constexpr int HD = ML ? 256 : 128, LPH = HD / 32;
    for (int row = F.gw; row < M; row += F.NGW) {
        const f32x4* p = (const f32x4*)(OF + (size_t)row * D + F.lane * 32);
        f32x4 v[8]; float ss = 0.f;
#pragma unroll
        for (int j = 0; j < 8; ++j) { v[j] = p[j]; ss += (v[j][0] * v[j][0] + v[j][1] * v[j][1]) + (v[j][2] * v[j][2] + v[j][3] * v[j][3]); }
#pragma unroll
        for (int o = 1; o < LPH; o <<= 1) ss += __shfl_xor(ss, o);
        const float rstd = 1.0f / sqrtf(ss * (1.0f / HD) + EPS);
        const int cih = (F.lane * 32) % HD;
        const u32x4* gp = (const u32x4*)(gate + (size_t)row * ldg + F.lane * 32);
        u32x4* yp = (u32x4*)(Y + (size_t)row * D + F.lane * 32);
#pragma unroll
        for (int j = 0; j < 4; ++j) { const u32x4 gw = gp[j]; const f32x4 g0 = *(const f32x4*)(gn + cih + 8 * j), g1 = *(const f32x4*)(gn + cih + 8 * j + 4);
            float gg[8] = {bflo(gw.x), bfhi(gw.x), bflo(gw.y), bfhi(gw.y), bflo(gw.z), bfhi(gw.z), bflo(gw.w), bfhi(gw.w)};
            if constexpr (ML) {
#pragma unroll
                for (int i = 0; i < 8; ++i) gg[i] = sigmoidf_(gg[i]); }
            const f32x4 a = v[2 * j] * rstd * g0, c = v[2 * j + 1] * rstd * g1;
            u32x4 w; w.x = pk2(a[0] * gg[0], a[1] * gg[1]); w.y = pk2(a[2] * gg[2], a[3] * gg[3]); w.z = pk2(c[0] * gg[4], c[1] * gg[5]); w.w = pk2(c[2] * gg[6], c[3] * gg[7]);
            yp[j] = w; }
    }
}
__device__ __forceinline__ void lru_conv(const Frame& F, const float* UR, const float* cw, const float* cb, float* UC, bf16* UCB) {
    const int total = M * (D / 4);
    for (int idx = F.bid * NT + F.tid; idx < total; idx += F.G * NT) {
        const int row = idx / (D / 4), c4 = (idx % (D / 4)) * 4, t = row % SEQ;
        f32x4 acc = *(const f32x4*)(cb + c4);
#pragma unroll
        for (int j = 0; j < 4; ++j) { const int dt = 3 - j; if (t - dt >= 0) acc += *(const f32x4*)(cw + j * D + c4) * *(const f32x4*)(UR + (size_t)(row - dt) * D + c4); }
        *(f32x4*)(UC + (size_t)row * D + c4) = acc; u32x2 w; w.x = pk2(acc[0], acc[1]); w.y = pk2(acc[2], acc[3]); *(u32x2*)(UCB + (size_t)row * D + c4) = w;
    }
}
__device__ __forceinline__ void lru_scan(const Frame& F, const float* AA, const float* INP, const bf16* GBR, bf16* Y) {
    LAS float* CP = (LAS float*)F.lds; LAS float* CH = CP + 16 * 32;
    const int seg = F.tid >> 5, chl = F.tid & 31;
    for (int unit = F.bid; unit < BATCH * 64; unit += F.G) {
        const int b = unit >> 6, c = (unit & 63) * 32 + chl; const size_t base = ((size_t)b * SEQ + seg * 128) * D + c;
        float P = 1.f, h = 0.f;
        for (int t0 = 0; t0 < 128; t0 += 16) { float a[16], x[16];
#pragma unroll
            for (int j = 0; j < 16; ++j) { a[j] = AA[base + (size_t)(t0 + j) * D]; x[j] = INP[base + (size_t)(t0 + j) * D]; }
#pragma unroll
            for (int j = 0; j < 16; ++j) { h = a[j] * h + x[j]; P *= a[j]; } }
        __syncthreads();
        CP[seg * 32 + chl] = P; CH[seg * 32 + chl] = h;
        __syncthreads();
        float carry = 0.f;
        for (int s = 0; s < seg; ++s) carry = CP[s * 32 + chl] * carry + CH[s * 32 + chl];
        h = carry;
        for (int t0 = 0; t0 < 128; t0 += 16) { float a[16], x[16]; unsigned short gg[16];
#pragma unroll
            for (int j = 0; j < 16; ++j) { a[j] = AA[base + (size_t)(t0 + j) * D]; x[j] = INP[base + (size_t)(t0 + j) * D]; gg[j] = GBR[base + (size_t)(t0 + j) * D]; }
#pragma unroll
            for (int j = 0; j < 16; ++j) { h = a[j] * h + x[j]; const float y = __uint_as_float((unsigned)gg[j] << 16) * h; Y[base + (size_t)(t0 + j) * D] = (bf16)(pk2(y, y) & 0xffffu); } }
    }
}
__device__ __forceinline__ void softmax_rows(const Frame& F, const float* S, bf16* P) {
    for (int row = F.gw; row < 16 * SEQ; row += F.NGW) {
        const f32x4 s = ((const f32x4*)(S + (size_t)row * NMEM))[F.lane];
        const float mx = wave_max(fmaxf(fmaxf(s[0], s[1]), fmaxf(s[2], s[3])));
        const f32x4 e = {__expf(s[0] - mx), __expf(s[1] - mx), __expf(s[2] - mx), __expf(s[3] - mx)};
        const float inv = 1.0f / wave_sum((e[0] + e[1]) + (e[2] + e[3]));
        u32x2 w; w.x = pk2(e[0] * inv, e[1] * inv); w.y = pk2(e[2] * inv, e[3] * inv); ((u32x2*)(P + (size_t)row * NMEM))[F.lane] = w;
    }
}


__device__ __forceinline__ int uni(int v) { return __builtin_amdgcn_readfirstlane(v); }
__device__ __forceinline__ Frame make_frame(unsigned ldsb) {
    Frame F; F.lds = (LAS unsigned char*)(size_t)__builtin_amdgcn_readfirstlane(ldsb);
    F.lane = (int)__builtin_amdgcn_mbcnt_hi(~0u, __builtin_amdgcn_mbcnt_lo(~0u, 0u));
    const unsigned key = hw_wave_key(); int w = 0;
#pragma unroll
    for (int i = 1; i < NWAVES; ++i) { const unsigned k = __builtin_amdgcn_readfirstlane(*(const LAS unsigned*)(F.lds + CTRL + 16 + 4 * i)); w = (k == key) ? i : w; }
    F.wave = w; F.tid = w * 64 + F.lane;
    F.bid = __builtin_amdgcn_readfirstlane(*(const LAS int*)(F.lds + CTRL + 48)); F.G = __builtin_amdgcn_readfirstlane(*(const LAS int*)(F.lds + CTRL + 52));
    F.gw = F.bid * NWAVES + F.wave; F.NGW = F.G * NWAVES; return F;
}
__device__ __forceinline__ void phase_end(const unsigned ldsb, int bar_) {
    if (uni(bar_)) { asm volatile("" ::: "memory"); const Frame F = make_frame(ldsb); XcdBarrier b; b.bar = (unsigned*)(F.ws() + WS_CTL); b.x = xb_xcc_id(); b.st = (volatile LAS unsigned*)(F.lds + CTRL); xcd_barrier(b, F.tid, (unsigned)F.G); }
}
#define PHASE_FN static __device__ __noinline__ __attribute__((not_tail_called)) void
#define PHASE_FN_G static __device__ __forceinline__ void

__device__ __forceinline__ int cvt_njobs(int l, int part) { return part == 0 ? ((l % 3) == 1 ? 2 + 1 + 32 : 2 + 1) : 3; }
__device__ __forceinline__ CvtJob cvt_job(const Frame& F, int l, int part, int j) {
    unsigned char* ws = F.ws(); const float* ng = F.in(I_NORMG); const int kind = l % 3, idx = l / 3;
    CvtJob J; J.gk = nullptr; J.off = 0; J.gu = 0; J.nvalid = 1 << 30;
    if (j == 0) { J.W = F.in(I_WGU) + (size_t)(l * 2 + part) * D * NGU; J.WT = (bf16*)(ws + WS_WGU + (size_t)(l * 2 + part) * SZ_WGU); J.K = D; J.ldw = NGU; J.nrows = NGU; J.gu = 1; J.gk = ng + ((size_t)l * 4 + (part ? 3 : 0)) * D; return J; }
    if (j == 1) { J.W = F.in(I_WDN) + (size_t)(l * 2 + part) * DFF * D; J.WT = (bf16*)(ws + WS_WDN + (size_t)(l * 2 + part) * SZ_WDN); J.K = DFF; J.ldw = D; J.nrows = D; return J; }
    if (part == 1) { J.K = D; J.ldw = D; J.nrows = D;
        if (kind == 0) { J.W = F.in(I_HGOUT) + (size_t)idx * D * D; J.WT = (bf16*)(ws + WS_HGOUT + (size_t)idx * SZ_WDD); }
        else if (kind == 1) { J.W = F.in(I_LRUOUT); J.WT = (bf16*)(ws + WS_LRUOUT); }
        else { J.W = F.in(I_MLOUT); J.WT = (bf16*)(ws + WS_MLOUT); }
        return J; }
    J.gk = ng + ((size_t)l * 4 + 1) * D; J.K = D;
    if (kind == 0) { J.W = F.in(I_HGIN) + (size_t)idx * D * 4 * D; J.WT = (bf16*)(ws + WS_HGIN + (size_t)idx * 4 * SZ_WDD); J.ldw = 4 * D; J.nrows = 4 * D; return J; }
    if (kind == 2) { J.W = F.in(I_MLIN); J.WT = (bf16*)(ws + WS_MLIN); J.ldw = ML_IN; J.nrows = ML_PROJ; return J; }
    if (j == 2) { J.W = F.in(I_LRUIN); J.WT = (bf16*)(ws + WS_LRUIN); J.ldw = 2 * D; J.nrows = 2 * D; return J; }
    { const int q = j - 3, g = q >> 4, blk = (q >> 1) & 7, jj = q & 1;
        J.gk = nullptr; J.W = F.in(g ? I_LRUWX : I_LRUWA) + (size_t)blk * 256 * 256; J.WT = (bf16*)(ws + WS_LRUG) + (size_t)(blk * 512 + jj * 256 + g * 128) * 256; J.K = 256; J.ldw = 256; J.nrows = 128; J.off = jj * 128; return J; }
}
__device__ __forceinline__ void convert_set(const Frame& F, int& rot, int l, int part, int num0 = 0, int num1 = 8) {
    const int nj = cvt_njobs(l, part);
    for (int j = 0; j < nj; ++j) { const CvtJob J = cvt_job(F, l, part, j); convert_job_rt(F, rot, J, num0, num1); }
}
constexpr int CVT_SC = 3;
PHASE_FN_G ph_prologue(unsigned ldsb, int bar_) {
    const Frame F = make_frame(ldsb);
    unsigned char* ws = F.ws(); int rot = 0;
    convert_set(F, rot, 0, 0);
    for (int l = 0; l < DEPTH; ++l) for (int kv = 0; kv < 2; ++kv) { CvtJob J; J.gk = nullptr; J.gu = 0; J.nvalid = 1 << 30; J.K = D; J.ldw = 2 * D; J.nrows = D; J.off = kv * D;
        J.W = F.in(I_XAKV) + (size_t)l * D * 2 * D; J.WT = (bf16*)(ws + (kv ? WS_WV : WS_WK) + (size_t)l * SZ_WDD); convert_job_rt(F, rot, J); }
    for (int l = 0; l < DEPTH; ++l) { CvtJob J; J.gk = nullptr; J.gu = 0; J.nvalid = 1 << 30; J.K = D; J.ldw = D; J.nrows = D; J.off = 0;
        J.W = F.in(I_XAO) + (size_t)l * D * D; J.WT = (bf16*)(ws + WS_WO + (size_t)l * SZ_WDD); convert_job_rt(F, rot, J); }
    { const float* wq = F.in(I_XAQ); const float* ngq = F.in(I_NORMG); bf16* wqn = (bf16*)(ws + WS_WQ);
      for (size_t i = (size_t)F.bid * NT + F.tid; i < (size_t)DEPTH * D * D / 8; i += (size_t)F.G * NT) { const size_t e = i * 8; const int l = (int)(e / ((size_t)D * D)), d = (int)((e / D) % D);
          const float g = ngq[((size_t)l * 4 + 2) * D + d]; const f32x4 a = __builtin_nontemporal_load((const f32x4*)(wq + e)), b = __builtin_nontemporal_load((const f32x4*)(wq + e + 4));
          u32x4 w; w.x = pk2(a[0] * g, a[1] * g); w.y = pk2(a[2] * g, a[3] * g); w.z = pk2(b[0] * g, b[1] * g); w.w = pk2(b[2] * g, b[3] * g); *(u32x4*)(wqn + e) = w; } }
    float* misc = (float*)(ws + WS_MISC);
    const int gt = F.bid * NT + F.tid, GT = F.G * NT;
    const float* hglb = F.in(I_HGLB); const float* lamp = F.in(I_LRULAM);
    for (int c = gt; c < 2048; c += GT) {
        const float p0 = hglb[c], p1 = hglb[2048 + c], p2 = hglb[4096 + c], p3 = hglb[6144 + c];
        const float mx = fmaxf(fmaxf(p0, p1), fmaxf(p2, p3)); const float e0 = expf(p0 - mx), e1 = expf(p1 - mx), e2 = expf(p2 - mx), e3 = expf(p3 - mx); const float inv = 1.0f / (e0 + e1 + e2 + e3);
        misc[MISC_LB / 4 + c] = 0.f; misc[MISC_LB / 4 + 2048 + c] = e1 * inv; misc[MISC_LB / 4 + 4096 + c] = (e1 + e2) * inv; misc[MISC_LB / 4 + 6144 + c] = (e1 + e2 + e3) * inv;
        const float lam = lamp[c]; const float sp = fmaxf(-lam, 0.f) + log1pf(expf(-fabsf(lam)));
        misc[MISC_C8 / 4 + c] = 8.0f * sp;
    }
    { const float* mlin = F.in(I_MLIN); const float* g21 = F.in(I_NORMG) + ((size_t)2 * 4 + 1) * D;
      bf16* wgb = (bf16*)(misc + MISC_MLWG / 4);
      for (int i = gt; i < 16 * 2048; i += GT) { const int c = i >> 11, k = i & 2047; const float w_ = g21[k] * mlin[(size_t)k * ML_IN + ML_PROJ + c]; wgb[i] = (bf16)(pk2(w_, w_) & 0xffffu); } }
    x_to_stream(F, F.in(I_X), (bf16*)(ws + WS_HB), misc + MISC_SSQ / 4);
    norm_rows<false>(F, F.in(I_MEM), F.in(I_MEMG), (bf16*)(ws + WS_MEMN), MMEM, nullptr, nullptr);
    phase_end(ldsb, bar_);
}

enum { NRM_FFN1 = 0, NRM_MIX = 1, NRM_ATT = 2, NRM_FFN2 = 3 };
PHASE_FN ph_final(unsigned ldsb) { const Frame F = make_frame(ldsb); unsigned char* ws = F.ws();
    if (X_F32) final_norm(F, (const float*)(ws + WS_X), F.in(I_FINALG), F.out()); else final_norm_bf(F, (const bf16*)(ws + WS_HB), (const float*)(ws + WS_MISC) + MISC_SSQ / 4, F.in(I_FINALG), F.out()); }
PHASE_FN_G ph_hg_recur(unsigned ldsb, int bar_) { const Frame F = make_frame(ldsb); unsigned char* ws = F.ws();
    bf16* QB = (bf16*)(ws + WS_P0); bf16* KB = QB + (size_t)M * D; bf16* VB = KB + (size_t)M * D; float* LF = (float*)(ws + WS_P1); float* OF = LF + (size_t)M * D;
    ck::hg_chunk_phase(F, QB, LF, KB, VB, OF); phase_end(ldsb, bar_); }
PHASE_FN ph_hg_norm(unsigned ldsb, int idx_, int bar_) { const Frame F = make_frame(ldsb); unsigned char* ws = F.ws(); const int idx = uni(idx_);
    bf16* GB = (bf16*)(ws + WS_P0) + (size_t)3 * M * D; float* OF = (float*)(ws + WS_P1) + (size_t)M * D;
    headnorm_rows<false>(F, OF, F.in(I_HGG) + idx * HG_D, GB, D, (bf16*)(ws + WS_YB)); phase_end(ldsb, bar_); }
PHASE_FN_G ph_ml_recur(unsigned ldsb, int bar_) { const Frame F = make_frame(ldsb); unsigned char* ws = F.ws();
    ck::ml_chunk_phase(F, (const bf16*)(ws + WS_P0), (const float*)(ws + WS_MISC) + MISC_GATES / 4, F.in(I_MLBIF), (float*)(ws + WS_P1)); phase_end(ldsb, bar_); }
PHASE_FN ph_ml_gates(unsigned ldsb, int bar_) { const Frame F = make_frame(ldsb); unsigned char* ws = F.ws(); const float* misc = (const float*)(ws + WS_MISC);
    ml_gates_rows(F, (const bf16*)(ws + WS_HB), misc + MISC_SSQ / 4, (const bf16*)(misc + MISC_MLWG / 4), (float*)(ws + WS_MISC) + MISC_GATES / 4); phase_end(ldsb, bar_); }
PHASE_FN ph_ml_norm(unsigned ldsb, int bar_) { const Frame F = make_frame(ldsb); unsigned char* ws = F.ws();
    headnorm_rows<true>(F, (const float*)(ws + WS_P1), F.in(I_MLG), (const bf16*)(ws + WS_P0) + 4096, ML_PROJ, (bf16*)(ws + WS_YB)); phase_end(ldsb, bar_); }
PHASE_FN ph_lru_conv(unsigned ldsb, int bar_) { const Frame F = make_frame(ldsb); unsigned char* ws = F.ws();
    lru_conv(F, (const float*)(ws + WS_P1), F.in(I_CONVW), F.in(I_CONVB), (float*)(ws + WS_P1) + (size_t)M * D, (bf16*)(ws + WS_P0) + (size_t)M * D); phase_end(ldsb, bar_); }
PHASE_FN ph_lru_scan(unsigned ldsb, int bar_) { const Frame F = make_frame(ldsb); unsigned char* ws = F.ws();
    lru_scan(F, (const float*)(ws + WS_P1) + (size_t)2 * M * D, (const float*)(ws + WS_P1), (const bf16*)(ws + WS_P0), (bf16*)(ws + WS_YB)); phase_end(ldsb, bar_); }
PHASE_FN ph_softmax(unsigned ldsb, int bar_) { const Frame F = make_frame(ldsb); unsigned char* ws = F.ws(); softmax_rows(F, (const float*)(ws + WS_SC), (bf16*)(ws + WS_PB)); phase_end(ldsb, bar_); }

PHASE_FN_G ph_gemm_kv(unsigned ldsb, int bar_) {
    const Frame F = make_frame(ldsb); unsigned char* ws = F.ws(); const int half = F.G >> 1;
    if (F.bid < half) { pg8::PlainSched<D, D, MMEM, 4 * D> S; S.gsub = half; S.coff = 0; S.init(F.lds, ws + WS_MEMN, ws + WS_WK);
        auto E = [=]() { const Frame F2 = make_frame(ldsb); unsigned char* ws = F2.ws(); return pg8::EpiBf16P{(bf16*)(ws + WS_KALL), 4 * D, 0, 0, 1.f, nullptr}; };
        pg8::gemm_phase(F.lds, F.tid, D, D, D, S, E); }
    else { pg8::PlainSched<D, D, MMEM, 4 * D> S; S.gsub = F.G - half; S.coff = half; S.init(F.lds, ws + WS_MEMN, ws + WS_WV);
        auto E = [=]() { const Frame F2 = make_frame(ldsb); unsigned char* ws = F2.ws(); return pg8::EpiBf16P{(bf16*)(ws + WS_VT), 4 * D, 0, 0, 1.f, nullptr}; };
        pg8::gemm_phase(F.lds, F.tid, D, D, D, S, E); }
    phase_end(ldsb, bar_);
}
PHASE_FN_G ph_gemm_mlin(unsigned ldsb, int bar_) {
    const Frame F = make_frame(ldsb); unsigned char* ws = F.ws();
    pg8::PlainSched<D, D, M, ML_PROJ> S; S.init(F.lds, ws + WS_HB, ws + WS_MLIN); auto E = [=]() { const Frame F2 = make_frame(ldsb); unsigned char* ws = F2.ws(); (void)ws; return pg8::EpiBf16P{(bf16*)(ws + WS_P0), ML_PROJ, 0, 0, 1.f, (const float*)(ws + WS_MISC) + MISC_SSQ / 4}; };
    pg8::gemm_phase(F.lds, F.tid, D, D, D, S, E); phase_end(ldsb, bar_);
}
PHASE_FN_G ph_gemm_qproj(unsigned ldsb, int l_, int bar_) {
    const Frame F = make_frame(ldsb); const int l = uni(l_); unsigned char* ws = F.ws();
    pg8::PlainSched<D, D, M, D> S; S.init(F.lds, ws + WS_HB, ws + WS_WQ + (size_t)l * SZ_WDD); auto E = [=]() { const Frame F2 = make_frame(ldsb); unsigned char* ws = F2.ws(); (void)ws; return pg8::EpiBf16P{(bf16*)(ws + WS_QB2), D, 0, 0, 1.f, (const float*)(ws + WS_MISC) + MISC_SSQ / 4}; };
    pg8::gemm_phase(F.lds, F.tid, D, D, D, S, E); phase_end(ldsb, bar_);
}
PHASE_FN_G ph_gemm_dn(unsigned ldsb, int l_, int f_, int bar_) {
    const Frame F = make_frame(ldsb); const int l = uni(l_), f = uni(f_) & 1; const float dsc = uni(f_) >= 2 ? 0.0f : 0.5f; unsigned char* ws = F.ws();
    pg8::PlainSched<DFF, DFF, M, D> S; S.init(F.lds, ws + WS_ACT, ws + WS_WDN + (size_t)(l * 2 + f) * SZ_WDN); auto E = [=]() { const Frame F2 = make_frame(ldsb); unsigned char* ws = F2.ws(); (void)ws; float* X = (float*)(ws + WS_X); const float* xin = (l == 0 && f == 0) ? F2.in(I_X) : X; return pg8::EpiResid{xin, X, (bf16*)(ws + WS_HB), (float*)(ws + WS_MISC) + MISC_SSQ / 4, dsc, F2.lds, F2.tid}; };
    pg8::gemm_phase(F.lds, F.tid, DFF, DFF, DFF, S, E); phase_end(ldsb, bar_);
}
enum { GR_MIXOUT = 0, GR_OPROJ, GR_PROBE0 };
PHASE_FN_G ph_gemm_resid(unsigned ldsb, int which_, int l_, int bar_) {
    const Frame F = make_frame(ldsb); const int which = uni(which_), l = uni(l_); unsigned char* ws = F.ws();
    const int kind = l % 3, idx = l / 3;
    const size_t wo = which == GR_OPROJ ? WS_WO + (size_t)l * SZ_WDD : (kind == 0 ? WS_HGOUT + (size_t)idx * SZ_WDD : (kind == 1 ? WS_LRUOUT : WS_MLOUT));
    const size_t ao = which == GR_OPROJ ? WS_OB : WS_YB; const float rs_ = which == GR_PROBE0 ? 0.0f : 1.0f;
    pg8::PlainSched<D, D, M, D> S; S.init(F.lds, ws + ao, ws + wo); auto E = [=]() { const Frame F2 = make_frame(ldsb); unsigned char* ws = F2.ws(); (void)ws; float* X = (float*)(ws + WS_X); return pg8::EpiResid{X, X, (bf16*)(ws + WS_HB), (float*)(ws + WS_MISC) + MISC_SSQ / 4, rs_, F2.lds, F2.tid}; };
    pg8::gemm_phase(F.lds, F.tid, D, D, D, S, E); phase_end(ldsb, bar_);
}
PHASE_FN_G ph_gemm_gu(unsigned ldsb, int l_, int f_, int bar_) {
    const Frame F = make_frame(ldsb); const int l = uni(l_), f = uni(f_); unsigned char* ws = F.ws();
    pg8::PlainSched<D, D, M, NGU> S; S.init(F.lds, ws + WS_HB, ws + WS_WGU + (size_t)(l * 2 + f) * SZ_WGU); auto E = [=]() { const Frame F2 = make_frame(ldsb); unsigned char* ws = F2.ws(); (void)ws; return pg8::EpiSwiGLU{(bf16*)(ws + WS_ACT), (const float*)(ws + WS_MISC) + MISC_SSQ / 4}; };
    pg8::gemm_phase(F.lds, F.tid, D, D, D, S, E);
    { constexpr int NU = (M / 256) * (NGU / 256); const int rounds = (NU + F.G - 1) / F.G, busy = NU - (rounds - 1) * F.G;
        const int nl = f ? l + 1 : l, np = f ? 0 : 1;
        if (nl < DEPTH && F.bid >= busy && busy < F.G) { Frame Fc = F; Fc.gw = (F.bid - busy) * NWAVES + F.wave; Fc.NGW = (F.G - busy) * NWAVES; int rot = 0; convert_set(Fc, rot, nl, np); } }
    phase_end(ldsb, bar_);
}
PHASE_FN_G ph_gemm_hgin(unsigned ldsb, int l_, int bar_) {
    const Frame F = make_frame(ldsb); const int l = uni(l_), idx = l / 3; unsigned char* ws = F.ws();
    pg8::PlainSched<D, D, M, 4 * D> S; S.init(F.lds, ws + WS_HB, ws + WS_HGIN + (size_t)idx * 4 * SZ_WDD);
    auto E = [=]() { const Frame F2 = make_frame(ldsb); unsigned char* ws = F2.ws(); (void)ws; return pg8::EpiHgIn{(bf16*)(ws + WS_P0), (float*)(ws + WS_P1), (const float*)(ws + WS_MISC) + MISC_LB / 4 + l * 2048, (const float*)(ws + WS_MISC) + MISC_SSQ / 4}; };
    pg8::gemm_phase(F.lds, F.tid, D, D, D, S, E); phase_end(ldsb, bar_);
}
PHASE_FN_G ph_gemm_lruin(unsigned ldsb, int bar_) {
    const Frame F = make_frame(ldsb); unsigned char* ws = F.ws();
    pg8::PlainSched<D, D, M, 2 * D> S; S.init(F.lds, ws + WS_HB, ws + WS_LRUIN); auto E = [=]() { const Frame F2 = make_frame(ldsb); unsigned char* ws = F2.ws(); (void)ws; return pg8::EpiLruIn{(bf16*)(ws + WS_P0), (float*)(ws + WS_P1), (const float*)(ws + WS_MISC) + MISC_SSQ / 4}; };
    pg8::gemm_phase(F.lds, F.tid, D, D, D, S, E); phase_end(ldsb, bar_);
}
PHASE_FN_G ph_gemm_lrugate(unsigned ldsb, int bar_) {
    const Frame F = make_frame(ldsb); unsigned char* ws = F.ws();
    bf16* UCB = (bf16*)(ws + WS_P0) + (size_t)M * D;
    pg8::PlainSched<D, 256, M, 4096, 1, 512> S; S.init(F.lds, UCB, ws + WS_LRUG);
    auto E = [=]() { const Frame F2 = make_frame(ldsb); unsigned char* ws = F2.ws(); (void)ws; float* UR = (float*)(ws + WS_P1); float* UC = UR + (size_t)M * D; float* AA = UC + (size_t)M * D; return pg8::EpiLruGate{UC, F2.in(I_LRUBA), F2.in(I_LRUBX), (const float*)(ws + WS_MISC) + MISC_C8 / 4, AA, UR}; };
    pg8::gemm_phase(F.lds, F.tid, D, 256, 256, S, E); phase_end(ldsb, bar_);
}
PHASE_FN_G ph_gemm_scores(unsigned ldsb, int l_, int bar_) {
    const Frame F = make_frame(ldsb); const int l = uni(l_); unsigned char* ws = F.ws();
    pg8::BatchSched S; S.init(F.lds, ws + WS_QB2, ws + WS_KALL + (size_t)l * D * 2);
    S.a_b = SEQ * D * 2; S.a_h = XA_D * 2; S.a_pm = 256 * D * 2; S.b_b = NMEM * 4 * D * 2; S.b_h = XA_D * 2; S.b_pn = 0; S.nM = SEQ / 256; S.nN = 1; S.nwg = 16 * S.nM;
    auto E = [=]() { const Frame F2 = make_frame(ldsb); unsigned char* ws = F2.ws(); (void)ws; return pg8::EpiF32Z{(float*)(ws + WS_SC), 0.044194173824159216f}; };
    pg8::gemm_phase(F.lds, F.tid, D, 4 * D, XA_D, S, E);
    phase_end(ldsb, bar_);
}
PHASE_FN_G ph_gemm_pv(unsigned ldsb, int l_, int bar_) {
    const Frame F = make_frame(ldsb); const int l = uni(l_); unsigned char* ws = F.ws();
    pg8::BatchSched S; S.init(F.lds, ws + WS_PB, ws + WS_VT + (size_t)l * D * MMEM * 2);
    S.a_b = 4 * SEQ * NMEM * 2; S.a_h = SEQ * NMEM * 2; S.a_pm = 256 * NMEM * 2; S.b_b = NMEM * 2; S.b_h = XA_D * MMEM * 2; S.b_pn = 256 * MMEM * 2; S.nM = SEQ / 256; S.nN = 2; S.nwg = 16 * S.nM * 2;
    auto E = [=]() { const Frame F2 = make_frame(ldsb); unsigned char* ws = F2.ws(); (void)ws; return pg8::EpiBf16P{(bf16*)(ws + WS_OB), D, (size_t)SEQ * D, XA_D, 1.f, nullptr}; };
    pg8::gemm_phase(F.lds, F.tid, NMEM, MMEM, NMEM, S, E);
    phase_end(ldsb, bar_);
}

PHASE_FN_G ph_attn(unsigned ldsb, int l_, int bar_) {
    const Frame F = make_frame(ldsb); const int l = uni(l_); unsigned char* ws = F.ws();
    for (int u = F.bid; u < 256; u += F.G) {
        const int z = u >> 4, pm = (u >> 1) & 7, pn = u & 1, b = z >> 2, h = z & 3;
        bf16* Pc = (bf16*)(ws + (pn ? WS_SC : WS_PB)) + ((size_t)z * SEQ + pm * 256) * NMEM;
        { pg8::OneSched S; S.A = (const char*)((const bf16*)(ws + WS_QB2) + ((size_t)b * SEQ + pm * 256) * D + h * XA_D); S.B = (const char*)((const bf16*)(ws + WS_KALL) + (size_t)b * NMEM * 4 * D + (size_t)l * D + h * XA_D); S.u0 = pg8::Unit{pm, 0, z};
          auto E = [=]() { const Frame F2 = make_frame(ldsb); return pg8::EpiSoftmax{Pc, 0.044194173824159216f, F2.lds}; };
          pg8::gemm_phase(F.lds, F.tid, D, 4 * D, XA_D, S, E); }
        if (F.tid == 0) __builtin_amdgcn_fence(__ATOMIC_ACQUIRE, "agent");
        asm volatile("s_waitcnt vmcnt(0)" ::: "memory"); __syncthreads();
        { pg8::OneSched S; S.A = (const char*)Pc; S.B = (const char*)((const bf16*)(ws + WS_VT) + ((size_t)l * D + h * XA_D + pn * 256) * MMEM + b * NMEM); S.u0 = pg8::Unit{pm, pn, z};
          auto E = [=]() { const Frame F2 = make_frame(ldsb); unsigned char* ws2 = F2.ws(); return pg8::EpiBf16P{(bf16*)(ws2 + WS_OB), D, (size_t)SEQ * D, XA_D, 1.f, nullptr}; };
          pg8::gemm_phase(F.lds, F.tid, NMEM, MMEM, NMEM, S, E); }
    }
    phase_end(ldsb, bar_);
}

__device__ __forceinline__ void gtut_units(const Frame& F, const unsigned ldsb, int la, int lb, int gsub, int coff) {
    unsigned char* ws = F.ws(); const int c = (F.bid >= coff && F.bid < coff + gsub) ? F.bid - coff : -1;
    { pg8::GtSched S{(const char*)(ws + WS_KALL), (const char*)(ws + WS_WQ), gsub, c, la * 128, lb * 128};
      auto E = [=]() { const Frame F2 = make_frame(ldsb); unsigned char* ws2 = F2.ws(); return pg8::EpiBf16P{(bf16*)(ws2 + WS_GT), D, (size_t)4 * NMEM * D, (size_t)NMEM * D, 1.f, nullptr}; };
      pg8::gemm_phase(F.lds, F.tid, 4 * D, D, XA_D, S, E); }
    { pg8::UtSched S{(const char*)(ws + WS_WO), (const char*)(ws + WS_VT), gsub, c, la * 128, lb * 128};
      auto E = [=]() { const Frame F2 = make_frame(ldsb); unsigned char* ws2 = F2.ws(); return pg8::EpiBf16P{(bf16*)(ws2 + WS_UT), 4 * NMEM, (size_t)D * 4 * NMEM, (size_t)NMEM, 1.f, nullptr}; };
      pg8::gemm_phase(F.lds, F.tid, D, 4 * D, XA_D, S, E); }
}
PHASE_FN_G ph_gemm_gtut(unsigned ldsb, int bar_) {
    const Frame F = make_frame(ldsb); gtut_units(F, ldsb, 0, 1, F.G, 0); phase_end(ldsb, bar_);
}
PHASE_FN_G ph_attn_scores(unsigned ldsb, int l_, int bar_) {
    const Frame F = make_frame(ldsb); const int l = uni(l_); unsigned char* ws = F.ws();
    pg8::ScSched S{(const char*)(ws + WS_HB), (const char*)(ws + WS_GT) + (size_t)l * 16 * NMEM * D * 2, F.G, F.bid};
    auto E = [=]() { const Frame F2 = make_frame(ldsb); unsigned char* ws2 = F2.ws(); return pg8::EpiSoftmax{(bf16*)(ws2 + WS_PB), 0.044194173824159216f, F2.lds, (const float*)(ws2 + WS_MISC) + MISC_SSQ / 4}; };
    pg8::gemm_phase(F.lds, F.tid, D, D, D, S, E);
    if (l + 1 < DEPTH) gtut_units(F, ldsb, l + 1, l + 2, F.G > 128 ? F.G - 128 : F.G, F.G > 128 ? 128 : 0);
    phase_end(ldsb, bar_);
}
PHASE_FN_G ph_gemm_attnout(unsigned ldsb, int l_, int bar_) {
    const Frame F = make_frame(ldsb); const int l = uni(l_); unsigned char* ws = F.ws();
    pg8::PlainSched<4 * NMEM, 4 * NMEM, M, D, 30, 0, 3, (unsigned)(D * 4 * NMEM * 2)> S; S.init(F.lds, ws + WS_PB, ws + WS_UT + (size_t)l * 4 * D * 4 * NMEM * 2);
    auto E = [=]() { const Frame F2 = make_frame(ldsb); unsigned char* ws2 = F2.ws(); float* X = (float*)(ws2 + WS_X); return pg8::EpiResid{X, X, (bf16*)(ws2 + WS_HB), (float*)(ws2 + WS_MISC) + MISC_SSQ / 4, 1.0f, F2.lds, F2.tid}; };
    pg8::gemm_phase(F.lds, F.tid, 4 * NMEM, 4 * NMEM, 4 * NMEM, S, E);
    phase_end(ldsb, bar_);
}

constexpr int SLOTS = 19, PH_LAYER0 = 3, PH_FINAL = PH_LAYER0 + DEPTH * SLOTS, N_PHASES = PH_FINAL + 1;
enum { SL_NORM0 = 0, SL_GU1, SL_DN1, SL_NORM1, SL_MIXIN, SL_MIXA, SL_MIXB, SL_MIXC, SL_MIXOUT, SL_NORM2, SL_QPROJ, SL_SCORES, SL_SOFTMAX, SL_PV, SL_OPROJ, SL_NORM3, SL_GU2, SL_DN2, SL_SPARE };
__host__ __device__ constexpr bool phase_used(int ph) {
    if (ph < PH_LAYER0 || ph == PH_FINAL) return true;
    const int l = (ph - PH_LAYER0) / SLOTS, s = (ph - PH_LAYER0) % SLOTS, kind = l % 3;
    if (s == SL_SPARE || s == SL_QPROJ || s == SL_SOFTMAX || s == SL_PV || s == SL_NORM0 || s == SL_NORM1 || s == SL_NORM2 || s == SL_NORM3) return false;
    if (s == SL_MIXC) return kind != 0;
    return true;
}
__device__ __forceinline__ int ctl_lo(unsigned ldsb) { return __builtin_amdgcn_readfirstlane(*(volatile LAS int*)((LAS unsigned char*)(size_t)ldsb + CTRL + 56)); }
__device__ __forceinline__ int ctl_hi(unsigned ldsb) { return __builtin_amdgcn_readfirstlane(*(volatile LAS int*)((LAS unsigned char*)(size_t)ldsb + CTRL + 60)); }
#define RUN(k, fn, ...) do { const int hi_ = ctl_hi(ldsb); if (ctl_lo(ldsb) <= (k) && (k) < hi_) fn(ldsb, ##__VA_ARGS__, ((k) + 1 < hi_) ? 1 : 0); } while (0)

template <int L> __device__ __forceinline__ void run_layer(const unsigned ldsb) {
    constexpr int pb = PH_LAYER0 + L * SLOTS, kind = L % 3;
    RUN(pb + SL_GU1, ph_gemm_gu, L, 0);
    RUN(pb + SL_DN1, ph_gemm_dn, L, 0);
    if constexpr (kind == 0) {
        RUN(pb + SL_MIXIN, ph_gemm_hgin, L);
        RUN(pb + SL_MIXA, ph_hg_recur);
        RUN(pb + SL_MIXB, ph_hg_norm, L / 3);
    } else if constexpr (kind == 1) {
        RUN(pb + SL_MIXIN, ph_gemm_lruin);
        RUN(pb + SL_MIXA, ph_lru_conv);
        RUN(pb + SL_MIXB, ph_gemm_lrugate);
        RUN(pb + SL_MIXC, ph_lru_scan);
    } else {
        RUN(pb + SL_MIXIN, ph_gemm_mlin);
        RUN(pb + SL_MIXA, ph_ml_gates);
        RUN(pb + SL_MIXB, ph_ml_recur);
        RUN(pb + SL_MIXC, ph_ml_norm);
    }
    RUN(pb + SL_MIXOUT, ph_gemm_resid, GR_MIXOUT, L);
    RUN(pb + SL_SCORES, ph_attn_scores, L);
    RUN(pb + SL_OPROJ, ph_gemm_attnout, L);
    RUN(pb + SL_GU2, ph_gemm_gu, L, 1);
    RUN(pb + SL_DN2, ph_gemm_dn, L, 1);
}

__global__ void __launch_bounds__(NT, 2) fwd_kernel(Args args) {
    extern __shared__ __attribute__((aligned(16))) unsigned char lds_raw[];
    LAS unsigned char* lds = (LAS unsigned char*)lds_raw;
    const unsigned ldsb = (unsigned)(size_t)lds;
    {
        const int tid = threadIdx.x, lane = tid & 63, wave = tid >> 6;
        LAS unsigned* cw = (LAS unsigned*)(lds + CTRL);
        if (tid < 4) cw[tid] = 0u;
        if (lane == 0) cw[4 + wave] = hw_wave_key();
        if (tid == 0) { cw[12] = blockIdx.x; cw[13] = gridDim.x; cw[14] = (unsigned)args.ph_lo; cw[15] = (unsigned)args.ph_hi;
            LAS unsigned long long* ap = (LAS unsigned long long*)(lds + CTRL + 64);
#pragma unroll
            for (int i = 0; i < 27; ++i) ap[i] = (unsigned long long)args.in[i];
            ap[27] = (unsigned long long)args.out; ap[28] = (unsigned long long)args.ws; }
        __syncthreads();
        if (args.ph_hi - args.ph_lo > 1 && tid == 0) (void)xb_add(&((unsigned*)(args.ws + WS_CTL))[XB_XCNT(xb_xcc_id())], 1u);
    }
    RUN(0, ph_prologue);
    RUN(1, ph_gemm_kv);
    RUN(2, ph_gemm_gtut);
    run_layer<0>(ldsb); run_layer<1>(ldsb); run_layer<2>(ldsb); run_layer<3>(ldsb);
    { if (ctl_lo(ldsb) <= PH_FINAL && PH_FINAL < ctl_hi(ldsb)) ph_final(ldsb); }
}

extern "C" void kernel_launch(void* const* d_in, const int* in_sizes, int n_in, void* d_out, int out_size, void* d_ws, size_t ws_size, hipStream_t stream) {
    static int grid = 0;
    if (grid == 0) {
        if (n_in != 27 || in_sizes[0] != M * D || out_size != M * D || ws_size < WS_END) { fprintf(stderr, "kernel_launch: unexpected shapes (n_in %d, in0 %d, out %d, ws %zu < %zu)\n", n_in, n_in > 0 ? in_sizes[0] : -1, out_size, ws_size, (size_t)WS_END); grid = -1; return; }
        int dev = 0, cus = 0, per_cu = 0;
        if (hipGetDevice(&dev) != hipSuccess || hipDeviceGetAttribute(&cus, hipDeviceAttributeMultiprocessorCount, dev) != hipSuccess) { grid = -1; return; }
        if (hipFuncSetAttribute((const void*)fwd_kernel, hipFuncAttributeMaxDynamicSharedMemorySize, LDS_BYTES) != hipSuccess) { fprintf(stderr, "kernel_launch: hipFuncSetAttribute failed\n"); grid = -1; return; }
        if (hipOccupancyMaxActiveBlocksPerMultiprocessor(&per_cu, (const void*)fwd_kernel, NT, LDS_BYTES) != hipSuccess || per_cu < 1) fprintf(stderr, "kernel_launch: occupancy query reports %d\n", per_cu);
        (void)hipGetLastError();
        grid = cus;
    }
    if (grid < 0) return;
    if (hipMemsetAsync((char*)d_ws + WS_CTL, 0, CTL_BYTES, stream) != hipSuccess) { fprintf(stderr, "kernel_launch: memset failed\n"); return; }
    Args a{};
    for (int i = 0; i < 27; ++i) a.in[i] = (const float*)d_in[i];
    a.out = (float*)d_out; a.ws = (unsigned char*)d_ws;
#if MK_ONE_LAUNCH
    a.ph_lo = 0; a.ph_hi = N_PHASES;
    hipLaunchKernelGGL(fwd_kernel, dim3(grid), dim3(NT), LDS_BYTES, stream, a);
#else
    for (int ph = 0; ph < N_PHASES; ++ph) { if (!phase_used(ph)) continue; a.ph_lo = ph; a.ph_hi = ph + 1;
        hipLaunchKernelGGL(fwd_kernel, dim3(grid), dim3(NT), LDS_BYTES, stream, a);
        const hipError_t le = hipPeekAtLastError(); if (le != hipSuccess) { fprintf(stderr, "kernel_launch: launch of phase %d failed: %s\n", ph, hipGetErrorName(le)); break; } }
#endif
}
```

Baseline: 6.491 ms.

## Store mixer intermediates (log-forget, LRU gates, recurrence outputs) in bf16

Converts the fp32 intermediate buffers used by the HGRN2, RG-LRU and mLSTM mixers to bf16. These are the log-forget gates, the LRU input and conv buffers, the decay and input terms, and the chunk-recurrence outputs read by head norm. The LRU gate epilogue now stores the log-decay and the scan takes its exp, so the fp32 UC copy is dropped and the conv output is written only as bf16. This roughly halves memory traffic through these memory-bound phases, at the cost of lower precision in the recurrent decay and output values.

Result: no change. 6.449 ms (-0.6%).

```diff
diff --git a/kernel.hip b/kernel.hip
--- a/kernel.hip
+++ b/kernel.hip
@@ -189,7 +189,7 @@
 typedef EpiResidT<(X_F32 != 0)> EpiResid;
 struct EpiHgIn {
     static constexpr bool PERM = true;
-    bf16* P0; float* LF; const float* lb; const float* SSQ;
+    bf16* P0; bf16* LF; const float* lb; const float* SSQ;
     __device__ __forceinline__ void operator()(const Acc& acc, const Unit& u, int wr, int wc, int fr, int fq) const {
         const int grp = u.pn >> 3; const int row0 = u.pm * BM + wr * 64 + fr, col0 = (u.pn & 7) * BM + wc * 32 + 8 * fq;
         float rs[2][4]; load_rstd(SSQ, row0, rs);
@@ -208,7 +208,7 @@
 #pragma unroll
                         for (int j = 0; j < 8; ++j) { const float e = __expf(-a[j]); const float sg = __builtin_amdgcn_rcpf(1.0f + e); const float om = 1.0f - lbv[j];
                             const float f = lbv[j] + om * sg; lf[j] = __logf(fmaxf(f, 1e-12f)); }
-                        *(f32x4*)(LF + o) = (f32x4){lf[0], lf[1], lf[2], lf[3]}; *(f32x4*)(LF + o + 4) = (f32x4){lf[4], lf[5], lf[6], lf[7]};
+                        { u32x4 w; w.x = pk2(lf[0], lf[1]); w.y = pk2(lf[2], lf[3]); w.z = pk2(lf[4], lf[5]); w.w = pk2(lf[6], lf[7]); *(u32x4*)(LF + o) = w; }
                         asm volatile("" ::: "memory"); }
             }
         } else {
@@ -231,7 +231,7 @@
 };
 struct EpiLruIn {
     static constexpr bool PERM = true;
-    bf16* GBR; float* UR; const float* SSQ;
+    bf16* GBR; bf16* UR; const float* SSQ;
     __device__ __forceinline__ void operator()(const Acc& acc, const Unit& u, int wr, int wc, int fr, int fq) const {
         const int grp = u.pn >> 3; const int row0 = u.pm * BM + wr * 64 + fr, col0 = (u.pn & 7) * BM + wc * 32 + 8 * fq;
         float rs[2][4]; load_rstd(SSQ, row0, rs);
@@ -243,12 +243,12 @@
                 for (int bj = 0; bj < 2; ++bj) { const f32x4 v0 = acc[ai][bj][m][0] * rs[ai][m], v1 = acc[ai][bj][m][1] * rs[ai][m]; const size_t o = ro + bj * HALF;
                     if (grp == 0) { u32x4 w; w.x = pk2(gelu_tanh_(v0[0]), gelu_tanh_(v0[1])); w.y = pk2(gelu_tanh_(v0[2]), gelu_tanh_(v0[3])); w.z = pk2(gelu_tanh_(v1[0]), gelu_tanh_(v1[1])); w.w = pk2(gelu_tanh_(v1[2]), gelu_tanh_(v1[3]));
                         *(u32x4*)(GBR + o) = w; }
-                    else { *(f32x4*)(UR + o) = v0; *(f32x4*)(UR + o + 4) = v1; } } }
+                    else { u32x4 w; w.x = pk2(v0[0], v0[1]); w.y = pk2(v0[2], v0[3]); w.z = pk2(v1[0], v1[1]); w.w = pk2(v1[2], v1[3]); *(u32x4*)(UR + o) = w; } } }
     }
 };
 struct EpiLruGate {
     static constexpr bool PERM = false;
-    const float* UC; const float* ba; const float* bx; const float* c8; float* AA; float* INP;
+    const bf16* UC; const float* ba; const float* bx; const float* c8; bf16* LA; bf16* INP;
     __device__ __forceinline__ void operator()(const Acc& acc, const Unit& u, int wr, int wc, int fr, int fq) const {
         const int row0 = u.pm * BM + wr * 64 + fr, ch0 = u.z * 256 + (u.pn & 1) * HALF + wc * 32 + 4 * fq;
 #pragma unroll
@@ -258,12 +258,12 @@
             for (int ai = 0; ai < 2; ++ai)
 #pragma unroll
                 for (int m = 0; m < 4; ++m) { const size_t o = (size_t)(row0 + ai * HALF + m * 16) * D + ch;
-                    const f32x4 uu = *(const f32x4*)(UC + o); const f32x4 pa = acc[ai][0][m][n] + vba, px = acc[ai][1][m][n] + vbx;
+                    const u32x2 uw = *(const u32x2*)(UC + o); const f32x4 uu = {bflo(uw.x), bfhi(uw.x), bflo(uw.y), bfhi(uw.y)}; const f32x4 pa = acc[ai][0][m][n] + vba, px = acc[ai][1][m][n] + vbx;
                     f32x4 av, iv;
 #pragma unroll
-                    for (int j = 0; j < 4; ++j) { const float r = sigmoidf_(pa[j]), ig = sigmoidf_(px[j]); const float la = -vc8[j] * r; const float a = __expf(la);
-                        const float mult = sqrtf(fmaxf(-expm1f(2.0f * la), 0.0f)); av[j] = a; iv[j] = mult * (ig * uu[j]); }
-                    *(f32x4*)(AA + o) = av; *(f32x4*)(INP + o) = iv; asm volatile("" ::: "memory"); } }
+                    for (int j = 0; j < 4; ++j) { const float r = sigmoidf_(pa[j]), ig = sigmoidf_(px[j]); const float la = -vc8[j] * r;
+                        const float mult = sqrtf(fmaxf(-expm1f(2.0f * la), 0.0f)); av[j] = la; iv[j] = mult * (ig * uu[j]); }
+                    { u32x2 wa, wi; wa.x = pk2(av[0], av[1]); wa.y = pk2(av[2], av[3]); wi.x = pk2(iv[0], iv[1]); wi.y = pk2(iv[2], iv[3]); *(u32x2*)(LA + o) = wa; *(u32x2*)(INP + o) = wi; } asm volatile("" ::: "memory"); } }
     }
 };
 struct EpiF32Z {
@@ -762,7 +762,13 @@
 __device__ __forceinline__ void tile_of(int tile, int& qi, int& kj) {
     qi = tile < 1 ? 0 : (tile < 3 ? 1 : (tile < 6 ? 2 : 3)); kj = tile - (qi * (qi + 1)) / 2; }
 
-__device__ __forceinline__ void hg_chunk_phase(const Frame& F, const bf16* QB, const float* LF, const bf16* KB, const bf16* VB, float* OF) {
+__device__ __forceinline__ void store_pairs(bf16* op, const f32x4& v, int lr) {
+    const bool odd = lr & 1;
+    const float r01 = __shfl_xor(odd ? v[0] : v[1], 1), r23 = __shfl_xor(odd ? v[2] : v[3], 1);
+    const unsigned w01 = odd ? pk2(r01, v[1]) : pk2(v[0], r01), w23 = odd ? pk2(r23, v[3]) : pk2(v[2], r23);
+    *(unsigned*)(op + (size_t)(odd ? 1 : 0) * D) = w01; *(unsigned*)(op + (size_t)(odd ? 3 : 2) * D) = w23;
+}
+__device__ __forceinline__ void hg_chunk_phase(const Frame& F, const bf16* QB, const bf16* LF, const bf16* KB, const bf16* VB, bf16* OF) {
     LAS bf16* QH = (LAS bf16*)(F.lds + O_QH); LAS bf16* KH = (LAS bf16*)(F.lds + O_KH); LAS bf16* QE = (LAS bf16*)(F.lds + O_QE); LAS bf16* KET = (LAS bf16*)(F.lds + O_KET);
     LAS bf16* VT = (LAS bf16*)(F.lds + O_VT); LAS bf16* P = (LAS bf16*)(F.lds + O_P); LAS bf16* SB = (LAS bf16*)(F.lds + O_SB);
     LAS float* EBC = (LAS float*)(F.lds + O_EBC); LAS float* TOT = (LAS float*)(F.lds + O_TOT);
@@ -774,17 +780,17 @@
         for (int e = tid; e < 64 * SS / 2; e += NT) ((LAS unsigned*)P)[e] = 0u;
         for (int e = tid; e < 48 * SK / 2; e += NT) ((LAS unsigned*)SB)[e] = 0u;
         f32x4 S0 = {0.f, 0.f, 0.f, 0.f}, S1 = {0.f, 0.f, 0.f, 0.f};
-        f32x2 lfA[8], lfB[8]; unsigned qvA[8], qvB[8]; u32x2 vvA, vvB;
+        unsigned lfA[8], lfB[8]; unsigned qvA[8], qvB[8]; u32x2 vvA, vvB;
         const size_t colb = (size_t)h * 128 + d2, colv = (size_t)h * 128 + vs * 32 + v4;
-        auto load = [&](f32x2 (&lf)[8], unsigned (&qv)[8], u32x2& vv, const int cc) { const size_t r0 = (size_t)b * SEQ + (size_t)cc * 64 + 8 * g;
-#pragma unroll
-            for (int tt = 0; tt < 8; ++tt) { lf[tt] = *(const f32x2*)(LF + (r0 + tt) * D + colb); qv[tt] = *(const unsigned*)(QB + (r0 + tt) * D + colb); }
+        auto load = [&](unsigned (&lfw)[8], unsigned (&qv)[8], u32x2& vv, const int cc) { const size_t r0 = (size_t)b * SEQ + (size_t)cc * 64 + 8 * g;
+#pragma unroll
+            for (int tt = 0; tt < 8; ++tt) { lfw[tt] = *(const unsigned*)(LF + (r0 + tt) * D + colb); qv[tt] = *(const unsigned*)(QB + (r0 + tt) * D + colb); }
             vv = *(const u32x2*)(VB + ((size_t)b * SEQ + (size_t)cc * 64 + sv) * D + colv); };
         load(lfA, qvA, vvA, 0); load(lfB, qvB, vvB, 1);
-        auto step = [&](f32x2 (&lf)[8], unsigned (&qv)[8], u32x2& vv, const int c) {
-            f32x2 loc[8]; { f32x2 run = {0.f, 0.f};
-#pragma unroll
-                for (int tt = 0; tt < 8; ++tt) { run += lf[tt]; loc[tt] = run; }
+        auto step = [&](unsigned (&lfw)[8], unsigned (&qv)[8], u32x2& vv, const int c) {
+            f32x2 lf[8], loc[8]; { f32x2 run = {0.f, 0.f};
+#pragma unroll
+                for (int tt = 0; tt < 8; ++tt) { lf[tt] = (f32x2){bflo(lfw[tt]), bfhi(lfw[tt])}; run += lf[tt]; loc[tt] = run; }
                 *(LAS f32x2*)(TOT + g * 128 + d2) = run; }
             __syncthreads();
             { u32x2 s0, s1; s0.x = pk2(S0[0], S0[1]); s0.y = pk2(S0[2], S0[3]); s1.x = pk2(S1[0], S1[1]); s1.y = pk2(S1[2], S1[3]);
@@ -814,7 +820,7 @@
             *(LAS u32x4*)(KET + d2 * SS + 8 * g) = (u32x4){ke0[0], ke0[1], ke0[2], ke0[3]}; *(LAS u32x4*)(KET + (d2 + 1) * SS + 8 * g) = (u32x4){ke1[0], ke1[1], ke1[2], ke1[3]};
             if (g == 0) *(LAS f32x2*)(EBC + d2) = (f32x2){__expf(bC.x), __expf(bC.y)};
             VT[(v4 + 0) * SS + sv] = (bf16)(vv.x & 0xffffu); VT[(v4 + 1) * SS + sv] = (bf16)(vv.x >> 16); VT[(v4 + 2) * SS + sv] = (bf16)(vv.y & 0xffffu); VT[(v4 + 3) * SS + sv] = (bf16)(vv.y >> 16);
-            if (c + 2 < SEQ / 64) load(lf, qv, vv, c + 2);
+            if (c + 2 < SEQ / 64) load(lfw, qv, vv, c + 2);
             __syncthreads();
             for (int tile = w; tile < 10; tile += 8) { int qi, kj; tile_of(tile, qi, kj);
                 f32x4 acc = {0.f, 0.f, 0.f, 0.f}; acc = mm(QH, SK, 16 * qi, KH, SK, koff[qi] + 16 * kj, 4, acc, lane);
@@ -824,9 +830,8 @@
             { const int tq = w & 3, nv = w >> 2; f32x4 acc = {0.f, 0.f, 0.f, 0.f};
                 acc = mm(P, SS, 16 * tq, VT, SS, 16 * nv, tq < 2 ? 1 : 2, acc, lane);
                 acc = mm(QE, SK, 16 * tq, SB, SK, 16 * nv, 4, acc, lane);
-                float* op = OF + ((size_t)b * SEQ + c * 64 + 16 * tq + 4 * lq) * D + h * 128 + vs * 32 + 16 * nv + lr;
-#pragma unroll
-                for (int r = 0; r < 4; ++r) op[(size_t)r * D] = acc[r]; }
+                bf16* op = OF + ((size_t)b * SEQ + c * 64 + 16 * tq + 4 * lq) * D + h * 128 + vs * 32 + 16 * nv + (lr & ~1);
+                store_pairs(op, acc, lr); }
             { f32x4 U0 = {0.f, 0.f, 0.f, 0.f}, U1 = {0.f, 0.f, 0.f, 0.f}; U0 = mm(KET, SS, 16 * w, VT, SS, 0, 2, U0, lane); U1 = mm(KET, SS, 16 * w, VT, SS, 16, 2, U1, lane);
                 const f32x4 dec = *(const LAS f32x4*)(EBC + 16 * w + 4 * lq); S0 = S0 * dec + U0; S1 = S1 * dec + U1; }
         };
@@ -834,7 +839,7 @@
     }
 }
 
-__device__ __forceinline__ void ml_chunk_phase(const Frame& F, const bf16* PB, const float* gates, const float* bif, float* OF) {
+__device__ __forceinline__ void ml_chunk_phase(const Frame& F, const bf16* PB, const float* gates, const float* bif, bf16* OF) {
     LAS bf16* QH = (LAS bf16*)(F.lds + O_QH); LAS bf16* KH = (LAS bf16*)(F.lds + O_KH); LAS bf16* KET = (LAS bf16*)(F.lds + O_KET);
     LAS bf16* VT = (LAS bf16*)(F.lds + O_VT); LAS bf16* P = (LAS bf16*)(F.lds + O_P); LAS bf16* SB = (LAS bf16*)(F.lds + O_SB);
     LAS float* GT0 = (LAS float*)(F.lds + O_GT + 2048);
@@ -891,10 +896,11 @@
                 num = mm(P, SS, 16 * tq, VT, SS, 16 * nv, ksn, num, lane); den = mm(P, SS, 16 * tq, VT, SS, 32, ksn, den, lane);
                 qs = mm(QH, SK, 16 * tq, SB, SK, 16 * nv, 4, qs, lane); qn = mm(QH, SK, 16 * tq, SB, SK, 32, 4, qn, lane);
                 const f32x4 eb = *(const LAS f32x4*)(EB + 16 * tq + 4 * lq);
-                float* op = OF + ((size_t)b * SEQ + c * 64 + 16 * tq + 4 * lq) * D + h * 256 + vs * 32 + 16 * nv + lr;
+                bf16* op = OF + ((size_t)b * SEQ + c * 64 + 16 * tq + 4 * lq) * D + h * 256 + vs * 32 + 16 * nv + (lr & ~1); f32x4 hv;
 #pragma unroll
                 for (int r = 0; r < 4; ++r) { const float nm = num[r] + eb[r] * qs[r]; float dn = den[r] + eb[r] * qn[r]; dn = __shfl(dn, lane & 48);
-                    op[(size_t)r * D] = nm / fmaxf(fabsf(dn), 1.0f); } }
+                    hv[r] = nm / fmaxf(fabsf(dn), 1.0f); }
+                store_pairs(op, hv, lr); }
             { f32x4 U0 = {0.f, 0.f, 0.f, 0.f}, U1 = U0, U2 = U0; U0 = mm(KET, SS, 16 * w, VT, SS, 0, 2, U0, lane); U1 = mm(KET, SS, 16 * w, VT, SS, 16, 2, U1, lane); U2 = mm(KET, SS, 16 * w, VT, SS, 32, 2, U2, lane);
                 const float dec = EC[0]; S0 = S0 * dec + U0; S1 = S1 * dec + U1; S2 = S2 * dec + U2; }
         };
@@ -904,13 +910,15 @@
 }
 
 template <bool ML>
-__device__ __forceinline__ void headnorm_rows(const Frame& F, const float* OF, const float* gn, const bf16* gate, int ldg, bf16* Y) {
+__device__ __forceinline__ void headnorm_rows(const Frame& F, const bf16* OF, const float* gn, const bf16* gate, int ldg, bf16* Y) {
     constexpr int HD = ML ? 256 : 128, LPH = HD / 32;
     for (int row = F.gw; row < M; row += F.NGW) {
-        const f32x4* p = (const f32x4*)(OF + (size_t)row * D + F.lane * 32);
+        const u32x4* p = (const u32x4*)(OF + (size_t)row * D + F.lane * 32);
         f32x4 v[8]; float ss = 0.f;
 #pragma unroll
-        for (int j = 0; j < 8; ++j) { v[j] = p[j]; ss += (v[j][0] * v[j][0] + v[j][1] * v[j][1]) + (v[j][2] * v[j][2] + v[j][3] * v[j][3]); }
+        for (int j = 0; j < 4; ++j) { const u32x4 w = p[j]; v[2 * j] = (f32x4){bflo(w.x), bfhi(w.x), bflo(w.y), bfhi(w.y)}; v[2 * j + 1] = (f32x4){bflo(w.z), bfhi(w.z), bflo(w.w), bfhi(w.w)}; }
+#pragma unroll
+        for (int j = 0; j < 8; ++j) ss += (v[j][0] * v[j][0] + v[j][1] * v[j][1]) + (v[j][2] * v[j][2] + v[j][3] * v[j][3]);
 #pragma unroll
         for (int o = 1; o < LPH; o <<= 1) ss += __shfl_xor(ss, o);
         const float rstd = 1.0f / sqrtf(ss * (1.0f / HD) + EPS);
@@ -928,17 +936,17 @@
             yp[j] = w; }
     }
 }
-__device__ __forceinline__ void lru_conv(const Frame& F, const float* UR, const float* cw, const float* cb, float* UC, bf16* UCB) {
+__device__ __forceinline__ void lru_conv(const Frame& F, const bf16* UR, const float* cw, const float* cb, bf16* UCB) {
     const int total = M * (D / 4);
     for (int idx = F.bid * NT + F.tid; idx < total; idx += F.G * NT) {
         const int row = idx / (D / 4), c4 = (idx % (D / 4)) * 4, t = row % SEQ;
         f32x4 acc = *(const f32x4*)(cb + c4);
 #pragma unroll
-        for (int j = 0; j < 4; ++j) { const int dt = 3 - j; if (t - dt >= 0) acc += *(const f32x4*)(cw + j * D + c4) * *(const f32x4*)(UR + (size_t)(row - dt) * D + c4); }
-        *(f32x4*)(UC + (size_t)row * D + c4) = acc; u32x2 w; w.x = pk2(acc[0], acc[1]); w.y = pk2(acc[2], acc[3]); *(u32x2*)(UCB + (size_t)row * D + c4) = w;
-    }
-}
-__device__ __forceinline__ void lru_scan(const Frame& F, const float* AA, const float* INP, const bf16* GBR, bf16* Y) {
+        for (int j = 0; j < 4; ++j) { const int dt = 3 - j; if (t - dt >= 0) { const u32x2 uw = *(const u32x2*)(UR + (size_t)(row - dt) * D + c4); acc += *(const f32x4*)(cw + j * D + c4) * (f32x4){bflo(uw.x), bfhi(uw.x), bflo(uw.y), bfhi(uw.y)}; } }
+        u32x2 w; w.x = pk2(acc[0], acc[1]); w.y = pk2(acc[2], acc[3]); *(u32x2*)(UCB + (size_t)row * D + c4) = w;
+    }
+}
+__device__ __forceinline__ void lru_scan(const Frame& F, const bf16* LA, const bf16* INP, const bf16* GBR, bf16* Y) {
     LAS float* CP = (LAS float*)F.lds; LAS float* CH = CP + 16 * 32;
     const int seg = F.tid >> 5, chl = F.tid & 31;
     for (int unit = F.bid; unit < BATCH * 64; unit += F.G) {
@@ -946,9 +954,9 @@
         float P = 1.f, h = 0.f;
         for (int t0 = 0; t0 < 128; t0 += 16) { float a[16], x[16];
 #pragma unroll
-            for (int j = 0; j < 16; ++j) { a[j] = AA[base + (size_t)(t0 + j) * D]; x[j] = INP[base + (size_t)(t0 + j) * D]; }
-#pragma unroll
-            for (int j = 0; j < 16; ++j) { h = a[j] * h + x[j]; P *= a[j]; } }
+            for (int j = 0; j < 16; ++j) { a[j] = ck::bf2f(LA[base + (size_t)(t0 + j) * D]); x[j] = ck::bf2f(INP[base + (size_t)(t0 + j) * D]); }
+#pragma unroll
+            for (int j = 0; j < 16; ++j) { a[j] = __expf(a[j]); h = a[j] * h + x[j]; P *= a[j]; } }
         __syncthreads();
         CP[seg * 32 + chl] = P; CH[seg * 32 + chl] = h;
         __syncthreads();
@@ -957,9 +965,9 @@
         h = carry;
         for (int t0 = 0; t0 < 128; t0 += 16) { float a[16], x[16]; unsigned short gg[16];
 #pragma unroll
-            for (int j = 0; j < 16; ++j) { a[j] = AA[base + (size_t)(t0 + j) * D]; x[j] = INP[base + (size_t)(t0 + j) * D]; gg[j] = GBR[base + (size_t)(t0 + j) * D]; }
-#pragma unroll
-            for (int j = 0; j < 16; ++j) { h = a[j] * h + x[j]; const float y = __uint_as_float((unsigned)gg[j] << 16) * h; Y[base + (size_t)(t0 + j) * D] = (bf16)(pk2(y, y) & 0xffffu); } }
+            for (int j = 0; j < 16; ++j) { a[j] = ck::bf2f(LA[base + (size_t)(t0 + j) * D]); x[j] = ck::bf2f(INP[base + (size_t)(t0 + j) * D]); gg[j] = GBR[base + (size_t)(t0 + j) * D]; }
+#pragma unroll
+            for (int j = 0; j < 16; ++j) { h = __expf(a[j]) * h + x[j]; const float y = __uint_as_float((unsigned)gg[j] << 16) * h; Y[base + (size_t)(t0 + j) * D] = (bf16)(pk2(y, y) & 0xffffu); } }
     }
 }
 __device__ __forceinline__ void softmax_rows(const Frame& F, const float* S, bf16* P) {
@@ -1047,21 +1055,21 @@
 PHASE_FN ph_final(unsigned ldsb) { const Frame F = make_frame(ldsb); unsigned char* ws = F.ws();
     if (X_F32) final_norm(F, (const float*)(ws + WS_X), F.in(I_FINALG), F.out()); else final_norm_bf(F, (const bf16*)(ws + WS_HB), (const float*)(ws + WS_MISC) + MISC_SSQ / 4, F.in(I_FINALG), F.out()); }
 PHASE_FN_G ph_hg_recur(unsigned ldsb, int bar_) { const Frame F = make_frame(ldsb); unsigned char* ws = F.ws();
-    bf16* QB = (bf16*)(ws + WS_P0); bf16* KB = QB + (size_t)M * D; bf16* VB = KB + (size_t)M * D; float* LF = (float*)(ws + WS_P1); float* OF = LF + (size_t)M * D;
+    bf16* QB = (bf16*)(ws + WS_P0); bf16* KB = QB + (size_t)M * D; bf16* VB = KB + (size_t)M * D; bf16* LF = (bf16*)(ws + WS_P1); bf16* OF = LF + (size_t)2 * M * D;
     ck::hg_chunk_phase(F, QB, LF, KB, VB, OF); phase_end(ldsb, bar_); }
 PHASE_FN ph_hg_norm(unsigned ldsb, int idx_, int bar_) { const Frame F = make_frame(ldsb); unsigned char* ws = F.ws(); const int idx = uni(idx_);
-    bf16* GB = (bf16*)(ws + WS_P0) + (size_t)3 * M * D; float* OF = (float*)(ws + WS_P1) + (size_t)M * D;
+    bf16* GB = (bf16*)(ws + WS_P0) + (size_t)3 * M * D; const bf16* OF = (const bf16*)(ws + WS_P1) + (size_t)2 * M * D;
     headnorm_rows<false>(F, OF, F.in(I_HGG) + idx * HG_D, GB, D, (bf16*)(ws + WS_YB)); phase_end(ldsb, bar_); }
 PHASE_FN_G ph_ml_recur(unsigned ldsb, int bar_) { const Frame F = make_frame(ldsb); unsigned char* ws = F.ws();
-    ck::ml_chunk_phase(F, (const bf16*)(ws + WS_P0), (const float*)(ws + WS_MISC) + MISC_GATES / 4, F.in(I_MLBIF), (float*)(ws + WS_P1)); phase_end(ldsb, bar_); }
+    ck::ml_chunk_phase(F, (const bf16*)(ws + WS_P0), (const float*)(ws + WS_MISC) + MISC_GATES / 4, F.in(I_MLBIF), (bf16*)(ws + WS_P1)); phase_end(ldsb, bar_); }
 PHASE_FN ph_ml_gates(unsigned ldsb, int bar_) { const Frame F = make_frame(ldsb); unsigned char* ws = F.ws(); const float* misc = (const float*)(ws + WS_MISC);
     ml_gates_rows(F, (const bf16*)(ws + WS_HB), misc + MISC_SSQ / 4, (const bf16*)(misc + MISC_MLWG / 4), (float*)(ws + WS_MISC) + MISC_GATES / 4); phase_end(ldsb, bar_); }
 PHASE_FN ph_ml_norm(unsigned ldsb, int bar_) { const Frame F = make_frame(ldsb); unsigned char* ws = F.ws();
-    headnorm_rows<true>(F, (const float*)(ws + WS_P1), F.in(I_MLG), (const bf16*)(ws + WS_P0) + 4096, ML_PROJ, (bf16*)(ws + WS_YB)); phase_end(ldsb, bar_); }
+    headnorm_rows<true>(F, (const bf16*)(ws + WS_P1), F.in(I_MLG), (const bf16*)(ws + WS_P0) + 4096, ML_PROJ, (bf16*)(ws + WS_YB)); phase_end(ldsb, bar_); }
 PHASE_FN ph_lru_conv(unsigned ldsb, int bar_) { const Frame F = make_frame(ldsb); unsigned char* ws = F.ws();
-    lru_conv(F, (const float*)(ws + WS_P1), F.in(I_CONVW), F.in(I_CONVB), (float*)(ws + WS_P1) + (size_t)M * D, (bf16*)(ws + WS_P0) + (size_t)M * D); phase_end(ldsb, bar_); }
+    lru_conv(F, (const bf16*)(ws + WS_P1), F.in(I_CONVW), F.in(I_CONVB), (bf16*)(ws + WS_P0) + (size_t)M * D); phase_end(ldsb, bar_); }
 PHASE_FN ph_lru_scan(unsigned ldsb, int bar_) { const Frame F = make_frame(ldsb); unsigned char* ws = F.ws();
-    lru_scan(F, (const float*)(ws + WS_P1) + (size_t)2 * M * D, (const float*)(ws + WS_P1), (const bf16*)(ws + WS_P0), (bf16*)(ws + WS_YB)); phase_end(ldsb, bar_); }
+    lru_scan(F, (const bf16*)(ws + WS_P1) + (size_t)4 * M * D, (const bf16*)(ws + WS_P1) + (size_t)2 * M * D, (const bf16*)(ws + WS_P0), (bf16*)(ws + WS_YB)); phase_end(ldsb, bar_); }
 PHASE_FN ph_softmax(unsigned ldsb, int bar_) { const Frame F = make_frame(ldsb); unsigned char* ws = F.ws(); softmax_rows(F, (const float*)(ws + WS_SC), (bf16*)(ws + WS_PB)); phase_end(ldsb, bar_); }
 
 PHASE_FN_G ph_gemm_kv(unsigned ldsb, int bar_) {
@@ -1110,19 +1118,19 @@
 PHASE_FN_G ph_gemm_hgin(unsigned ldsb, int l_, int bar_) {
     const Frame F = make_frame(ldsb); const int l = uni(l_), idx = l / 3; unsigned char* ws = F.ws();
     pg8::PlainSched<D, D, M, 4 * D> S; S.init(F.lds, ws + WS_HB, ws + WS_HGIN + (size_t)idx * 4 * SZ_WDD);
-    auto E = [=]() { const Frame F2 = make_frame(ldsb); unsigned char* ws = F2.ws(); (void)ws; return pg8::EpiHgIn{(bf16*)(ws + WS_P0), (float*)(ws + WS_P1), (const float*)(ws + WS_MISC) + MISC_LB / 4 + l * 2048, (const float*)(ws + WS_MISC) + MISC_SSQ / 4}; };
+    auto E = [=]() { const Frame F2 = make_frame(ldsb); unsigned char* ws = F2.ws(); (void)ws; return pg8::EpiHgIn{(bf16*)(ws + WS_P0), (bf16*)(ws + WS_P1), (const float*)(ws + WS_MISC) + MISC_LB / 4 + l * 2048, (const float*)(ws + WS_MISC) + MISC_SSQ / 4}; };
     pg8::gemm_phase(F.lds, F.tid, D, D, D, S, E); phase_end(ldsb, bar_);
 }
 PHASE_FN_G ph_gemm_lruin(unsigned ldsb, int bar_) {
     const Frame F = make_frame(ldsb); unsigned char* ws = F.ws();
-    pg8::PlainSched<D, D, M, 2 * D> S; S.init(F.lds, ws + WS_HB, ws + WS_LRUIN); auto E = [=]() { const Frame F2 = make_frame(ldsb); unsigned char* ws = F2.ws(); (void)ws; return pg8::EpiLruIn{(bf16*)(ws + WS_P0), (float*)(ws + WS_P1), (const float*)(ws + WS_MISC) + MISC_SSQ / 4}; };
+    pg8::PlainSched<D, D, M, 2 * D> S; S.init(F.lds, ws + WS_HB, ws + WS_LRUIN); auto E = [=]() { const Frame F2 = make_frame(ldsb); unsigned char* ws = F2.ws(); (void)ws; return pg8::EpiLruIn{(bf16*)(ws + WS_P0), (bf16*)(ws + WS_P1), (const float*)(ws + WS_MISC) + MISC_SSQ / 4}; };
     pg8::gemm_phase(F.lds, F.tid, D, D, D, S, E); phase_end(ldsb, bar_);
 }
 PHASE_FN_G ph_gemm_lrugate(unsigned ldsb, int bar_) {
     const Frame F = make_frame(ldsb); unsigned char* ws = F.ws();
     bf16* UCB = (bf16*)(ws + WS_P0) + (size_t)M * D;
     pg8::PlainSched<D, 256, M, 4096, 1, 512> S; S.init(F.lds, UCB, ws + WS_LRUG);
-    auto E = [=]() { const Frame F2 = make_frame(ldsb); unsigned char* ws = F2.ws(); (void)ws; float* UR = (float*)(ws + WS_P1); float* UC = UR + (size_t)M * D; float* AA = UC + (size_t)M * D; return pg8::EpiLruGate{UC, F2.in(I_LRUBA), F2.in(I_LRUBX), (const float*)(ws + WS_MISC) + MISC_C8 / 4, AA, UR}; };
+    auto E = [=]() { const Frame F2 = make_frame(ldsb); unsigned char* ws = F2.ws(); (void)ws; bf16* P1b = (bf16*)(ws + WS_P1); return pg8::EpiLruGate{(const bf16*)(ws + WS_P0) + (size_t)M * D, F2.in(I_LRUBA), F2.in(I_LRUBX), (const float*)(ws + WS_MISC) + MISC_C8 / 4, P1b + (size_t)4 * M * D, P1b + (size_t)2 * M * D}; };
     pg8::gemm_phase(F.lds, F.tid, D, 256, 256, S, E); phase_end(ldsb, bar_);
 }
 PHASE_FN_G ph_gemm_scores(unsigned ldsb, int l_, int bar_) {
```
